# Kernel tuning notes

Hardware: AMD Instinct MI355X
Metric: run time of the kernel (lower is better)

Reference implementation:

```python
"""Hybrid diffusion / flow-matching backbone: DEPTH layers of a parallel-head-group trunk.

Each layer (pre-RMSNorm, adaLN shift/scale/gate from SiLU(cond), plain residual adds):
  x += 1/2 * gate1 * SwiGLU_a(mod(norm(x)))                 (macaron half-step FFN)
  x += gate2 * W_out[ GLA | GatedDeltaNet | S5 ](mod(norm(x)))  (one combined input projection,
       columns partitioned among the three mixers, outputs concatenated into one output projection)
  x += 1/2 * gate3 * SwiGLU_b(mod(norm(x)))                 (macaron half-step FFN)
final RMSNorm.  All mixers are bidirectional: one scan per direction with separate decay/gate
parameters, directions summed.  Context tokens (un-noised prefix) run through the same weights
modulated by c_ctx and read only context; latent tokens start every scan (both directions) from
that direction's final context state.

Inputs:  x_prompt (BATCH, SEQ, D_MODEL) context tokens of new requests;
         x_sample (DEC_BATCH, DEC_SEQ, D_MODEL) noisy latent tokens (grid rows = DEC_SEQ // GRID_W);
         c (DEC_BATCH, D_MODEL) conditioning vectors;
         state_gla (DEC_BATCH, DEPTH, 2, GLA_HEADS, GLA_DK, GLA_DV) cached final context GLA states
         state_gdn (DEC_BATCH, DEPTH, 2, GDN_HEADS, GDN_DK, GDN_DV) cached final context delta-rule states
         state_s5_re / state_s5_im (DEC_BATCH, DEPTH, 2, S5_GROUPS, S5_P) cached final context S5 states
         (axis 2 = direction: 0 forward, 1 backward), then c_ctx and the weights.
Output tuple: (y_prompt (BATCH, SEQ, D_MODEL), y_sample (DEC_BATCH, DEC_SEQ, D_MODEL),
               new_state_gla (BATCH, DEPTH, 2, GLA_HEADS, GLA_DK, GLA_DV),
               new_state_gdn (BATCH, DEPTH, 2, GDN_HEADS, GDN_DK, GDN_DV),
               new_state_s5_re (BATCH, DEPTH, 2, S5_GROUPS, S5_P),
               new_state_s5_im (BATCH, DEPTH, 2, S5_GROUPS, S5_P)).
"""
import math
import jax, jax.numpy as jnp
from jax import lax

D_MODEL = 1024
BATCH = 16
SEQ = 256
DEPTH = 2
DEC_BATCH = 2
DEC_SEQ = 2048

GRID_W = 64
CHUNK = 64
EPS = 1e-6
FFN_DIM = 2816
N_MOD = 9
GLA_HEADS = 4
GLA_DK = 32
GLA_DV = 64
GLA_RANK = 16
GLA_GATE_NORM = 16.0
GDN_HEADS = 4
GDN_DK = 128
GDN_DV = 128
GDN_CONV = 5
S5_GROUPS = 16
S5_CH = 16
S5_P = 64
GLA_W = GLA_HEADS * GLA_DV
GDN_W = GDN_HEADS * GDN_DV
S5_W = S5_GROUPS * S5_CH
MIX_W = GLA_W + GDN_W + S5_W
IN_SIZES = (GLA_HEADS * GLA_DK, GLA_HEADS * GLA_DK, GLA_W, GLA_RANK, GLA_RANK, GLA_W,
            GDN_HEADS * GDN_DK, GDN_HEADS * GDN_DK, GDN_W, GDN_HEADS, GDN_HEADS, GDN_HEADS, GDN_HEADS, GDN_W,
            S5_W)
IN_OFFSETS = tuple(sum(IN_SIZES[:i + 1]) for i in range(len(IN_SIZES) - 1))
IN_W = sum(IN_SIZES)


def _f32(a):
    return a.astype(jnp.float32)


def _rmsnorm(x, w):
    x32 = _f32(x)
    y = x32 * lax.rsqrt(jnp.mean(x32 * x32, axis=-1, keepdims=True) + EPS)
    return y * _f32(w)


def _l2norm(x):
    return x * lax.rsqrt(jnp.sum(x * x, axis=-1, keepdims=True) + EPS)


def _flip(t):
    return jnp.flip(t, axis=1)


def _chunk(t):
    b, n, h, d = t.shape
    return t.reshape(b, n // CHUNK, CHUNK, h, d).transpose(1, 0, 3, 2, 4)


def _unchunk(t):
    n, b, h, c, d = t.shape
    return t.transpose(1, 0, 3, 2, 4).reshape(b, n * c, h, d)


def _swiglu(h, w_gate, w_up, w_down):
    return (jax.nn.silu(h @ _f32(w_gate)) * (h @ _f32(w_up))) @ _f32(w_down)


def _short_conv(x, w, rows):
    b, n, ch = x.shape
    xr = x.reshape(b * rows, n // rows, ch)
    y = lax.conv_general_dilated(xr, _f32(w)[:, None, :], window_strides=(1,),
                                 padding=[(GDN_CONV // 2, GDN_CONV // 2)],
                                 dimension_numbers=('NWC', 'WIO', 'NWC'), feature_group_count=ch)
    return y.reshape(b, n, ch)


def _gla_chunked(q, k, v, log_g, s0):
    qc, kc, vc, gc = (_chunk(t) for t in (q, k, v, log_g))
    bcum = jnp.cumsum(gc, axis=-2)
    incl = jnp.tril(jnp.ones((CHUNK, CHUNK), bool))
    rel = jnp.where(incl[:, :, None], bcum[..., :, None, :] - bcum[..., None, :, :], -jnp.inf)
    att = jnp.einsum('nbhtd,nbhsd,nbhtsd->nbhts', qc, kc, jnp.exp(rel))
    o_intra = jnp.einsum('nbhts,nbhse->nbhte', att, vc)
    q_dec = qc * jnp.exp(bcum)
    k_dec = kc * jnp.exp(bcum[..., -1:, :] - bcum)
    dec_last = jnp.exp(bcum[..., -1, :])

    def step(s, inp):
        qd, kd, vv, dl = inp
        o = jnp.einsum('bhtd,bhde->bhte', qd, s)
        s = dl[..., None] * s + jnp.einsum('bhtd,bhte->bhde', kd, vv)
        return s, o

    s_fin, o_inter = lax.scan(step, s0, (q_dec, k_dec, vc, dec_last))
    return _unchunk(o_inter + o_intra), s_fin


def _gdn_chunked(q, k, v, log_a, beta, s0):
    qc, kc, vc = (_chunk(t) for t in (q, k, v))
    g = jnp.cumsum(_chunk(log_a[..., None])[..., 0], axis=-1)
    bt = _chunk(beta[..., None])[..., 0]
    incl = jnp.tril(jnp.ones((CHUNK, CHUNK), bool))
    strict = jnp.tril(jnp.ones((CHUNK, CHUNK), bool), -1)
    decay = jnp.exp(jnp.where(incl, g[..., :, None] - g[..., None, :], -jnp.inf))
    lmat = jnp.where(strict, decay, 0.0) * jnp.einsum('nbhtd,nbhsd->nbhts', kc, kc) * bt[..., :, None]
    eg = jnp.exp(g)
    rhs = jnp.concatenate([(bt * eg)[..., None] * kc, bt[..., None] * vc], axis=-1)
    sol = lax.linalg.triangular_solve(jnp.eye(CHUNK, dtype=lmat.dtype) + lmat, rhs,
                                      left_side=True, lower=True)
    w, u0 = jnp.split(sol, [kc.shape[-1]], axis=-1)
    qk = jnp.einsum('nbhtd,nbhsd->nbhts', qc, kc) * decay
    k_dec = kc * jnp.exp(g[..., -1:] - g)[..., None]
    eg_last = eg[..., -1]

    def step(s, inp):
        w_c, u0_c, q_c, kd_c, qk_c, eg_c, egl_c = inp
        u = u0_c - jnp.einsum('bhtd,bhde->bhte', w_c, s)
        o = eg_c[..., None] * jnp.einsum('bhtd,bhde->bhte', q_c, s) + jnp.einsum('bhts,bhse->bhte', qk_c, u)
        s = egl_c[..., None, None] * s + jnp.einsum('bhtd,bhte->bhde', kd_c, u)
        return s, o

    s_fin, o = lax.scan(step, s0, (w, u0, qc, k_dec, qk, eg, eg_last))
    return _unchunk(o), s_fin


def _s5_scan(u, lam_re, lam_im, log_step, b_re, b_im, c_re, c_im, h0_re, h0_im):
    lam = lax.complex(_f32(lam_re), _f32(lam_im))
    lam_dt = lam * jnp.exp(_f32(log_step))[:, None]
    lam_bar = jnp.exp(lam_dt)
    b_bar = ((lam_bar - 1.0) / lam)[..., None] * lax.complex(_f32(b_re), _f32(b_im))
    c_mat = lax.complex(_f32(c_re), _f32(c_im))
    bu = jnp.einsum('gpc,bngc->bngp', b_bar, u.astype(jnp.complex64))
    a = jnp.broadcast_to(lam_bar, bu.shape)

    def combine(left, right):
        a_l, b_l = left
        a_r, b_r = right
        return a_r * a_l, a_r * b_l + b_r

    _, h = lax.associative_scan(combine, (a, bu), axis=1)
    n = u.shape[1]
    pos = jnp.arange(1, n + 1, dtype=jnp.float32)[:, None, None]
    h = h + jnp.exp(lam_dt[None] * pos)[None] * lax.complex(_f32(h0_re), _f32(h0_im))[:, None]
    y = jnp.real(jnp.einsum('gcp,bngp->bngc', c_mat, h))
    return y, h[:, -1]


def _token_mix(h, rows, states, p, l):
    st_gla, st_gdn, st_s5_re, st_s5_im = (_f32(s) for s in states)
    b, n, _ = h.shape
    (gq, gk, gv, glr_f, glr_b, gog, dq, dk, dv, da_f, da_b, db_f, db_b, dog, su) = jnp.split(
        h @ _f32(p['w_in'][l]), IN_OFFSETS, axis=-1)

    q = gq.reshape(b, n, GLA_HEADS, GLA_DK) * GLA_DK ** -0.5
    k = gk.reshape(b, n, GLA_HEADS, GLA_DK)
    v = gv.reshape(b, n, GLA_HEADS, GLA_DV)
    o_gla = jnp.zeros((b, n, GLA_HEADS, GLA_DV), jnp.float32)
    fin_gla = []
    for d, lowrank in enumerate((glr_f, glr_b)):
        lg = jax.nn.log_sigmoid(lowrank @ _f32(p['gla_gk_up'][l, d]) + _f32(p['gla_gk_bias'][l, d])) / GLA_GATE_NORM
        lg = lg.reshape(b, n, GLA_HEADS, GLA_DK)
        args = (q, k, v, lg) if d == 0 else tuple(_flip(t) for t in (q, k, v, lg))
        o, s = _gla_chunked(*args, st_gla[:, d])
        o_gla = o_gla + (o if d == 0 else _flip(o))
        fin_gla.append(s)
    o_gla = _rmsnorm(o_gla, p['gla_norm_w'][l]) * jax.nn.silu(gog.reshape(b, n, GLA_HEADS, GLA_DV))
    o_gla = o_gla.reshape(b, n, GLA_W)

    qkv = jax.nn.silu(_short_conv(jnp.concatenate([dq, dk, dv], axis=-1), p['gdn_conv_w'][l], rows))
    q, k, v = jnp.split(qkv, [GDN_HEADS * GDN_DK, 2 * GDN_HEADS * GDN_DK], axis=-1)
    q = _l2norm(q.reshape(b, n, GDN_HEADS, GDN_DK)) * GDN_DK ** -0.5
    k = _l2norm(k.reshape(b, n, GDN_HEADS, GDN_DK))
    v = v.reshape(b, n, GDN_HEADS, GDN_DV)
    o_gdn = jnp.zeros((b, n, GDN_HEADS, GDN_DV), jnp.float32)
    fin_gdn = []
    for d, (a_raw, b_raw) in enumerate(((da_f, db_f), (da_b, db_b))):
        log_a = -jnp.exp(_f32(p['gdn_a_log'][l, d])) * jax.nn.softplus(a_raw + _f32(p['gdn_dt_bias'][l, d]))
        beta = jax.nn.sigmoid(b_raw)
        args = (q, k, v, log_a, beta) if d == 0 else tuple(_flip(t) for t in (q, k, v, log_a, beta))
        o, s = _gdn_chunked(*args, st_gdn[:, d])
        o_gdn = o_gdn + (o if d == 0 else _flip(o))
        fin_gdn.append(s)
    o_gdn = _rmsnorm(o_gdn, p['gdn_norm_w'][l]) * jax.nn.silu(dog.reshape(b, n, GDN_HEADS, GDN_DV))
    o_gdn = o_gdn.reshape(b, n, GDN_W)

    u = su.reshape(b, n, S5_GROUPS, S5_CH)
    y = u * _f32(p['s5_d'][l]).reshape(S5_GROUPS, S5_CH)
    fin_s5 = []
    for d in range(2):
        ud = u if d == 0 else _flip(u)
        yd, hf = _s5_scan(ud, p['s5_lam_re'][l, d], p['s5_lam_im'][l, d], p['s5_log_step'][l, d],
                          p['s5_b_re'][l, d], p['s5_b_im'][l, d], p['s5_c_re'][l, d], p['s5_c_im'][l, d],
                          st_s5_re[:, d], st_s5_im[:, d])
        y = y + (yd if d == 0 else _flip(yd))
        fin_s5.append(hf)
    g = jax.nn.gelu(y.reshape(b, n, S5_W))
    o_s5 = g * jax.nn.sigmoid(g @ _f32(p['s5_w_glu'][l]) + _f32(p['s5_b_glu'][l]))

    out = jnp.concatenate([o_gla, o_gdn, o_s5], axis=-1) @ _f32(p['w_out'][l])
    h_s5 = jnp.stack(fin_s5, axis=1)
    new = (jnp.stack(fin_gla, axis=1), jnp.stack(fin_gdn, axis=1), jnp.real(h_s5), jnp.imag(h_s5))
    return out, new


def _trunk(x, cond, rows, states, p):
    act = x.dtype
    sc = jax.nn.silu(_f32(cond))
    finals = []
    for l in range(DEPTH):
        mod = (sc @ _f32(p['w_ada'][l]) + _f32(p['b_ada'][l]))[:, None, :]
        sh1, sc1, g1, sh2, sc2, g2, sh3, sc3, g3 = jnp.split(mod, N_MOD, axis=-1)
        h = _rmsnorm(x, p['norm_w'][l, 0]) * (1.0 + sc1) + sh1
        x = x + (0.5 * g1 * _swiglu(h, p['ffn_w_gate'][l, 0], p['ffn_w_up'][l, 0], p['ffn_w_down'][l, 0])).astype(act)
        h = _rmsnorm(x, p['norm_w'][l, 1]) * (1.0 + sc2) + sh2
        y, st = _token_mix(h, rows, tuple(s[:, l] for s in states), p, l)
        x = x + (g2 * y).astype(act)
        h = _rmsnorm(x, p['norm_w'][l, 2]) * (1.0 + sc3) + sh3
        x = x + (0.5 * g3 * _swiglu(h, p['ffn_w_gate'][l, 1], p['ffn_w_up'][l, 1], p['ffn_w_down'][l, 1])).astype(act)
        finals.append(st)
    return _rmsnorm(x, p['final_norm_w']).astype(act), finals


def setup_inputs(seed: int = 0) -> dict:
    key = jax.random.key(seed)
    keys = jax.random.split(key, 40)

    def nrm(i, shape, s):
        return jax.random.normal(keys[i], shape, jnp.float32) * s

    def unif(i, shape, lo, hi):
        return jax.random.uniform(keys[i], shape, jnp.float32, minval=lo, maxval=hi)

    L = DEPTH
    dt = jnp.exp(unif(14, (L, 2, GDN_HEADS), math.log(1e-3), math.log(1e-1)))
    n_idx = jnp.arange(S5_P, dtype=jnp.float32)
    return {
        'x_prompt': nrm(0, (BATCH, SEQ, D_MODEL), 1.0),
        'x_sample': nrm(1, (DEC_BATCH, DEC_SEQ, D_MODEL), 1.0),
        'c': nrm(2, (DEC_BATCH, D_MODEL), 1.0),
        'state_gla': nrm(3, (DEC_BATCH, L, 2, GLA_HEADS, GLA_DK, GLA_DV), 0.1),
        'state_gdn': nrm(4, (DEC_BATCH, L, 2, GDN_HEADS, GDN_DK, GDN_DV), 0.1),
        'state_s5_re': nrm(5, (DEC_BATCH, L, 2, S5_GROUPS, S5_P), 0.5),
        'state_s5_im': nrm(6, (DEC_BATCH, L, 2, S5_GROUPS, S5_P), 0.5),
        'c_ctx': nrm(7, (D_MODEL,), 1.0),
        'w_ada': nrm(8, (L, D_MODEL, N_MOD * D_MODEL), D_MODEL ** -0.5),
        'b_ada': nrm(9, (L, N_MOD * D_MODEL), 0.02),
        'norm_w': 1.0 + nrm(10, (L, 3, D_MODEL), 0.05),
        'ffn_w_gate': nrm(11, (L, 2, D_MODEL, FFN_DIM), D_MODEL ** -0.5),
        'ffn_w_up': nrm(12, (L, 2, D_MODEL, FFN_DIM), D_MODEL ** -0.5),
        'ffn_w_down': nrm(13, (L, 2, FFN_DIM, D_MODEL), FFN_DIM ** -0.5),
        'w_in': nrm(15, (L, D_MODEL, IN_W), D_MODEL ** -0.5),
        'gla_gk_up': nrm(16, (L, 2, GLA_RANK, GLA_HEADS * GLA_DK), GLA_RANK ** -0.5),
        'gla_gk_bias': nrm(17, (L, 2, GLA_HEADS * GLA_DK), 0.1),
        'gla_norm_w': 1.0 + nrm(18, (L, GLA_DV), 0.05),
        'gdn_conv_w': nrm(19, (L, GDN_CONV, 2 * GDN_HEADS * GDN_DK + GDN_W), GDN_CONV ** -0.5),
        'gdn_a_log': jnp.log(unif(20, (L, 2, GDN_HEADS), 1.0, 16.0)),
        'gdn_dt_bias': dt + jnp.log(-jnp.expm1(-dt)),
        'gdn_norm_w': 1.0 + nrm(21, (L, GDN_DV), 0.05),
        's5_lam_re': -0.5 + nrm(22, (L, 2, S5_GROUPS, S5_P), 0.01),
        's5_lam_im': math.pi * n_idx + nrm(23, (L, 2, S5_GROUPS, S5_P), 0.01),
        's5_log_step': unif(24, (L, 2, S5_GROUPS), math.log(1e-3), math.log(1e-1)),
        's5_b_re': nrm(25, (L, 2, S5_GROUPS, S5_P, S5_CH), (2 * S5_CH) ** -0.5),
        's5_b_im': nrm(26, (L, 2, S5_GROUPS, S5_P, S5_CH), (2 * S5_CH) ** -0.5),
        's5_c_re': nrm(27, (L, 2, S5_GROUPS, S5_CH, S5_P), (2 * S5_P) ** -0.5),
        's5_c_im': nrm(28, (L, 2, S5_GROUPS, S5_CH, S5_P), (2 * S5_P) ** -0.5),
        's5_d': nrm(29, (L, S5_W), 1.0),
        's5_w_glu': nrm(30, (L, S5_W, S5_W), S5_W ** -0.5),
        's5_b_glu': nrm(31, (L, S5_W), 0.02),
        'w_out': nrm(32, (L, MIX_W, D_MODEL), MIX_W ** -0.5),
        'final_norm_w': 1.0 + nrm(33, (D_MODEL,), 0.05),
    }


def reference(x_prompt, x_sample, c, state_gla, state_gdn, state_s5_re, state_s5_im, c_ctx,
              w_ada, b_ada, norm_w, ffn_w_gate, ffn_w_up, ffn_w_down, w_in,
              gla_gk_up, gla_gk_bias, gla_norm_w, gdn_conv_w, gdn_a_log, gdn_dt_bias, gdn_norm_w,
              s5_lam_re, s5_lam_im, s5_log_step, s5_b_re, s5_b_im, s5_c_re, s5_c_im, s5_d,
              s5_w_glu, s5_b_glu, w_out, final_norm_w):
    p = dict(w_ada=w_ada, b_ada=b_ada, norm_w=norm_w, ffn_w_gate=ffn_w_gate, ffn_w_up=ffn_w_up,
             ffn_w_down=ffn_w_down, w_in=w_in, gla_gk_up=gla_gk_up, gla_gk_bias=gla_gk_bias,
             gla_norm_w=gla_norm_w, gdn_conv_w=gdn_conv_w, gdn_a_log=gdn_a_log, gdn_dt_bias=gdn_dt_bias,
             gdn_norm_w=gdn_norm_w, s5_lam_re=s5_lam_re, s5_lam_im=s5_lam_im, s5_log_step=s5_log_step,
             s5_b_re=s5_b_re, s5_b_im=s5_b_im, s5_c_re=s5_c_re, s5_c_im=s5_c_im, s5_d=s5_d,
             s5_w_glu=s5_w_glu, s5_b_glu=s5_b_glu, w_out=w_out, final_norm_w=final_norm_w)

    b_ctx = x_prompt.shape[0]
    zero_states = (jnp.zeros((b_ctx, DEPTH, 2, GLA_HEADS, GLA_DK, GLA_DV), jnp.float32),
                   jnp.zeros((b_ctx, DEPTH, 2, GDN_HEADS, GDN_DK, GDN_DV), jnp.float32),
                   jnp.zeros((b_ctx, DEPTH, 2, S5_GROUPS, S5_P), jnp.float32),
                   jnp.zeros((b_ctx, DEPTH, 2, S5_GROUPS, S5_P), jnp.float32))
    y_prompt, ctx_finals = _trunk(x_prompt, c_ctx[None, :], 1, zero_states, p)
    new_state_gla = jnp.stack([f[0] for f in ctx_finals], axis=1).astype(state_gla.dtype)
    new_state_gdn = jnp.stack([f[1] for f in ctx_finals], axis=1).astype(state_gdn.dtype)
    new_state_s5_re = jnp.stack([f[2] for f in ctx_finals], axis=1).astype(state_s5_re.dtype)
    new_state_s5_im = jnp.stack([f[3] for f in ctx_finals], axis=1).astype(state_s5_im.dtype)

    rows = x_sample.shape[1] // GRID_W
    y_sample, _ = _trunk(x_sample, c, rows, (state_gla, state_gdn, state_s5_re, state_s5_im), p)
    return (y_prompt, y_sample, new_state_gla, new_state_gdn, new_state_s5_re, new_state_s5_im)
```

## Files before the change

kernel.hip:

```cpp
#include <hip/hip_runtime.h>
#include <cstdio>
#include <cstdint>
#define LAS __attribute__((address_space(3)))
#define GAS __attribute__((address_space(1)))
namespace pg8 {
#define PG8_LAS __attribute__((address_space(3)))
typedef unsigned short bf16_t;
typedef short bf16x8 __attribute__((ext_vector_type(8)));
typedef float f32x4 __attribute__((ext_vector_type(4)));
typedef unsigned u32x4 __attribute__((ext_vector_type(4)));
constexpr int BM = 256, BK = 64, HALF = 128, HTB = HALF * BK * 2  , STAGE_BYTES = 8 * HTB, NXCD = 8, WGM = 8;

__host__ __device__ __forceinline__ int lds_byte(int r, int c) { const int st = (r >> 4) * 2 + (c >> 5), rr = r & 15, cc = c & 31, ob = rr * 64 + cc * 2; return st * 1024 + (ob ^ (((ob >> 9) & 1) << 5)); }
__host__ __device__ __forceinline__ void stage_rc(int b, int& R, int& C) { const int st = b / 1024, sb = b % 1024, swz = sb ^ (((sb >> 9) & 1) << 5); R = (st >> 1) * 16 + swz / 64; C = (st & 1) * 32 + (swz % 64) / 2; }
__host__ __device__ __forceinline__ int perm32(int rho) { const int n = rho >> 4, i = rho & 15; return 8 * (i >> 2) + 4 * n + (i & 3); }

struct Unit { int pm, pn, kh, idx; };
struct Gemm { const bf16_t* A; const bf16_t* Bt; int M, N, K, ld; };

struct StaticOrder {
    int nM, nN, nNr, nwg, G, c;
    __host__ __device__ void init(int M, int N, int G_, int c_, int ksplit = 1, int bn = BM) { nM = M / BM; nNr = N / bn; nN = nNr * ksplit; nwg = nM * nN; G = G_; c = c_; }
    __host__ __device__ bool next(int i, Unit& u) const {
        const long L = (long)i * G + c; if (L >= nwg) return false;
        int wgid = (int)L; { const int q = nwg / NXCD, r = nwg % NXCD, xcd = wgid % NXCD, off = wgid / NXCD; wgid = (xcd < r ? xcd * (q + 1) : r * (q + 1) + (xcd - r) * q) + off; }
        const int nig = WGM * nN, gid = wgid / nig, fm = gid * WGM, gsz = (nM - fm) < WGM ? (nM - fm) : WGM;
        u.pm = fm + ((wgid % nig) % gsz); const int pnr = (wgid % nig) / gsz; u.pn = pnr % nNr; u.kh = pnr / nNr; u.idx = i; return true;
    }
    __device__ __forceinline__ void a_ready(const Unit&) const {}
    __device__ __forceinline__ void done(const Unit&) const {}
};

__device__ __forceinline__ unsigned cvt_pk_bf16(float lo, float hi) { unsigned r; asm volatile("v_cvt_pk_bf16_f32 %0, %1, %2" : "=v"(r) : "v"(lo), "v"(hi)); return r; }
typedef float f32x2 __attribute__((ext_vector_type(2)));
template <class Epi, class Sched, bool ALIGN_EPI = false, bool SP2 = false, bool NB1 = false>
__device__ __forceinline__ void gemm_phase(PG8_LAS unsigned char* lds, const Gemm g, const Sched& S, const Epi& E, const int tid) {
    const int wid = __builtin_amdgcn_readfirstlane(tid >> 6), lane = tid & 63, wr = wid >> 2, wc = wid & 3, fr = lane & 15, fq = lane >> 4;
    const int K = g.K, ld = g.ld, nt = K / BK;
    unsigned voffA[2], voffB[2];
#pragma unroll
    for (int i = 0; i < 2; ++i) { int R, C; stage_rc(tid * 16 + i * 8192, R, C); const int Rb = Epi::PERM ? ((R & ~31) + perm32(R & 31)) : R;
        voffA[i] = (unsigned)(R * ld + C) * 2u; voffB[i] = (unsigned)(Rb * ld + C) * 2u; }
    const size_t kstep = (size_t)(BK * 2);
    const size_t hstep = (size_t)HALF * ld * 2;
    const size_t tstep = 2 * hstep;
    const unsigned ldsw = (unsigned)wid * 1024u;
    const int aoff = lds_byte(wr * 64 + fr, fq * 8), boff = lds_byte(wc * 32 + fr, fq * 8);
#define PG8_SA(b, h) (((b) * 2 + (h)) * HTB)
#define PG8_SB(b, h) ((4 + (b) * 2 + (h)) * HTB)
#define PG8_STAGE(bufoff, gbase, voff) do { _Pragma("unroll") for (int _i = 0; _i < 2; ++_i) \
        __builtin_amdgcn_global_load_lds((const unsigned*)((const char*)(gbase) + (voff)[_i]), (PG8_LAS unsigned*)(lds + (bufoff) + ldsw + _i * 8192), 16, 0, 0); } while (0)
#define PG8_LDA(dst, b, h) do { _Pragma("unroll") for (int m = 0; m < 4; ++m) _Pragma("unroll") for (int k = 0; k < 2; ++k) dst[m][k] = *(const PG8_LAS bf16x8*)(lds + PG8_SA(b, h) + aoff + m * 2048 + k * 1024); } while (0)
#define PG8_LDB(dst, b, h) do { _Pragma("unroll") for (int n = 0; n < 2; ++n) _Pragma("unroll") for (int k = 0; k < 2; ++k) dst[n][k] = *(const PG8_LAS bf16x8*)(lds + PG8_SB(b, h) + boff + n * 2048 + k * 1024); } while (0)
#define PG8_MMA(ai, bj, At, Bt) do { __builtin_amdgcn_s_setprio(1); _Pragma("unroll") for (int m = 0; m < 4; ++m) _Pragma("unroll") for (int n = 0; n < 2; ++n) _Pragma("unroll") for (int k = 0; k < 2; ++k) \
        acc[ai][bj][m][n] = __builtin_amdgcn_mfma_f32_16x16x32_bf16(Bt[n][k], At[m][k], acc[ai][bj][m][n], 0, 0, 0); __builtin_amdgcn_s_setprio(0); } while (0)
#define PG8_WAIT_V(n) asm volatile("s_waitcnt vmcnt(" #n ")" ::: "memory")
#define PG8_WAIT_L(n) asm volatile("s_waitcnt lgkmcnt(" #n ")" ::: "memory")
#define PG8_BAR __builtin_amdgcn_s_barrier()
#define PG8_SCHED __builtin_amdgcn_sched_barrier(0)
    Unit cur, nxt; int ui = 0;
    if (!S.next(0, cur)) return;
    f32x4 acc[2][2][4][2];
#pragma unroll
    for (int a = 0; a < 2; ++a)
#pragma unroll
        for (int b = 0; b < 2; ++b)
#pragma unroll
            for (int m = 0; m < 4; ++m)
#pragma unroll
                for (int n = 0; n < 2; ++n) acc[a][b][m][n] = (f32x4){0.f, 0.f, 0.f, 0.f};
    bf16x8 At[4][2], B0[2][2], B1[2][2];
    const char* cA = (const char*)g.A + (size_t)cur.pm * tstep + (size_t)cur.kh * K * 2; const char* cB = (const char*)g.Bt + (size_t)cur.pn * (NB1 ? hstep : tstep) + (size_t)cur.kh * K * 2;
    S.a_ready(cur);
    if constexpr (SP2) {
        PG8_STAGE(PG8_SB(0, 0), cB, voffB); if constexpr (!NB1) PG8_STAGE(PG8_SB(0, 1), cB + hstep, voffB); PG8_STAGE(PG8_SA(0, 0), cA, voffA); PG8_STAGE(PG8_SA(0, 1), cA + hstep, voffA);
        if (wr == 1) PG8_BAR;
        PG8_WAIT_V(2); PG8_BAR;
        PG8_STAGE(PG8_SB(1, 0), cB + kstep, voffB); PG8_STAGE(PG8_SA(1, 0), cA + kstep, voffA); if constexpr (!NB1) PG8_STAGE(PG8_SB(1, 1), cB + hstep + kstep, voffB);
        if constexpr (NB1) PG8_WAIT_V(4); else PG8_WAIT_V(6);
        PG8_BAR;
    } else {
        PG8_STAGE(PG8_SB(0, 0), cB, voffB); PG8_STAGE(PG8_SA(0, 0), cA, voffA); PG8_STAGE(PG8_SB(0, 1), cB + hstep, voffB); PG8_STAGE(PG8_SA(0, 1), cA + hstep, voffA);
        if (wr == 1) PG8_BAR;
        PG8_WAIT_V(4); PG8_BAR;
        PG8_STAGE(PG8_SB(1, 0), cB + kstep, voffB); PG8_STAGE(PG8_SA(1, 0), cA + kstep, voffA); PG8_STAGE(PG8_SB(1, 1), cB + hstep + kstep, voffB);
        PG8_WAIT_V(6); PG8_BAR;
    }
    for (;;) {
        const bool has_next = S.next(ui + 1, nxt);
        const char* nA = has_next ? (const char*)g.A + (size_t)nxt.pm * tstep + (size_t)nxt.kh * K * 2 : cA; const char* nB = has_next ? (const char*)g.Bt + (size_t)nxt.pn * (NB1 ? hstep : tstep) + (size_t)nxt.kh * K * 2 : cB;
        for (int t = 0; t < nt; t += 2) {
            const bool last = (t == nt - 2);
            const char* a1 = cA + (size_t)(t + 1) * kstep;
            const char* a2 = last ? nA : cA + (size_t)(t + 2) * kstep; const char* b2 = last ? nB : cB + (size_t)(t + 2) * kstep;
            const char* a3 = a2 + kstep; const char* b3 = b2 + kstep;
            if (last && has_next) S.a_ready(nxt);
            if constexpr (SP2) {
            if constexpr (!NB1) {
            PG8_LDB(B0, 0, 0); PG8_LDB(B1, 0, 1); PG8_SCHED; PG8_LDA(At, 0, 0); PG8_STAGE(PG8_SA(1, 1), a1 + hstep, voffA);
            PG8_WAIT_V(8); PG8_WAIT_L(0); PG8_BAR; PG8_MMA(0, 0, At, B0); PG8_MMA(0, 1, At, B1); PG8_BAR; PG8_SCHED;
            PG8_LDA(At, 0, 1); PG8_STAGE(PG8_SB(0, 0), b2, voffB); PG8_STAGE(PG8_SB(0, 1), b2 + hstep, voffB); PG8_STAGE(PG8_SA(0, 0), a2, voffA);
            PG8_WAIT_V(8); PG8_WAIT_L(0); PG8_BAR; PG8_MMA(1, 0, At, B0); PG8_MMA(1, 1, At, B1); PG8_BAR; PG8_SCHED;
            PG8_LDB(B0, 1, 0); PG8_LDB(B1, 1, 1); PG8_SCHED; PG8_LDA(At, 1, 0); PG8_STAGE(PG8_SA(0, 1), a2 + hstep, voffA);
            PG8_WAIT_V(8); PG8_WAIT_L(0); PG8_BAR; PG8_MMA(0, 0, At, B0); PG8_MMA(0, 1, At, B1); PG8_BAR; PG8_SCHED;
            PG8_LDA(At, 1, 1); PG8_STAGE(PG8_SB(1, 0), b3, voffB); PG8_STAGE(PG8_SB(1, 1), b3 + hstep, voffB); PG8_STAGE(PG8_SA(1, 0), a3, voffA);
            PG8_WAIT_V(8); PG8_WAIT_L(0); PG8_BAR; PG8_MMA(1, 0, At, B0); PG8_MMA(1, 1, At, B1); PG8_BAR; PG8_SCHED;
            } else {
            PG8_LDB(B0, 0, 0); PG8_SCHED; PG8_LDA(At, 0, 0); PG8_STAGE(PG8_SA(1, 1), a1 + hstep, voffA);
            PG8_WAIT_V(6); PG8_WAIT_L(0); PG8_BAR; PG8_MMA(0, 0, At, B0); PG8_BAR; PG8_SCHED;
            PG8_LDA(At, 0, 1); PG8_STAGE(PG8_SB(0, 0), b2, voffB); PG8_STAGE(PG8_SA(0, 0), a2, voffA);
            PG8_WAIT_V(6); PG8_WAIT_L(0); PG8_BAR; PG8_MMA(1, 0, At, B0); PG8_BAR; PG8_SCHED;
            PG8_LDB(B0, 1, 0); PG8_SCHED; PG8_LDA(At, 1, 0); PG8_STAGE(PG8_SA(0, 1), a2 + hstep, voffA);
            PG8_WAIT_V(6); PG8_WAIT_L(0); PG8_BAR; PG8_MMA(0, 0, At, B0); PG8_BAR; PG8_SCHED;
            PG8_LDA(At, 1, 1); PG8_STAGE(PG8_SB(1, 0), b3, voffB); PG8_STAGE(PG8_SA(1, 0), a3, voffA);
            PG8_WAIT_V(6); PG8_WAIT_L(0); PG8_BAR; PG8_MMA(1, 0, At, B0); PG8_BAR; PG8_SCHED;
            }
            } else {
            PG8_LDB(B0, 0, 0); PG8_SCHED; PG8_LDA(At, 0, 0); PG8_STAGE(PG8_SA(1, 1), a1 + hstep, voffA);
            PG8_WAIT_L(8); PG8_BAR; PG8_WAIT_L(0); PG8_MMA(0, 0, At, B0); PG8_BAR; PG8_SCHED;
            PG8_LDB(B1, 0, 1); PG8_STAGE(PG8_SB(0, 0), b2, voffB);
            PG8_BAR; PG8_WAIT_L(0); PG8_MMA(0, 1, At, B1); PG8_BAR;
            PG8_LDA(At, 0, 1); PG8_STAGE(PG8_SA(0, 0), a2, voffA);
            PG8_BAR; PG8_WAIT_L(0); PG8_MMA(1, 0, At, B0); PG8_BAR; PG8_SCHED;
            PG8_STAGE(PG8_SB(0, 1), b2 + hstep, voffB);
            PG8_WAIT_V(6); PG8_BAR; PG8_MMA(1, 1, At, B1); PG8_BAR;
            PG8_LDB(B0, 1, 0); PG8_SCHED; PG8_LDA(At, 1, 0); PG8_STAGE(PG8_SA(0, 1), a2 + hstep, voffA);
            PG8_WAIT_L(8); PG8_BAR; PG8_WAIT_L(0); PG8_MMA(0, 0, At, B0); PG8_BAR; PG8_SCHED;
            PG8_LDB(B1, 1, 1); PG8_STAGE(PG8_SB(1, 0), b3, voffB);
            PG8_BAR; PG8_WAIT_L(0); PG8_MMA(0, 1, At, B1); PG8_BAR;
            PG8_LDA(At, 1, 1); PG8_STAGE(PG8_SA(1, 0), a3, voffA);
            PG8_BAR; PG8_WAIT_L(0); PG8_MMA(1, 0, At, B0); PG8_BAR; PG8_SCHED;
            PG8_STAGE(PG8_SB(1, 1), b3 + hstep, voffB);
            PG8_WAIT_V(6); PG8_BAR; PG8_MMA(1, 1, At, B1); PG8_BAR;
            }
        }
        if constexpr (ALIGN_EPI) { if (wr == 0) PG8_BAR; }
        if constexpr (!Epi::AFTER_DRAIN) { E(acc, cur, wr, wc, fr, fq); S.done(cur); }
        if (!has_next) break;
#pragma unroll
        for (int a = 0; a < 2; ++a)
#pragma unroll
            for (int b = 0; b < 2; ++b)
#pragma unroll
                for (int m = 0; m < 4; ++m)
#pragma unroll
                    for (int n = 0; n < 2; ++n) acc[a][b][m][n] = (f32x4){0.f, 0.f, 0.f, 0.f};
        cur = nxt; cA = nA; cB = nB; ++ui;
        if constexpr (ALIGN_EPI) { if (wr == 1) PG8_BAR; }
    }
    PG8_WAIT_V(0);
    if constexpr (!ALIGN_EPI) { if (wr == 0) PG8_BAR; }
    PG8_BAR;
    if constexpr (Epi::AFTER_DRAIN) { E.fused(acc, cur, wr, wc, fr, fq, lds, wid, lane); S.done(cur); }
#undef PG8_SA
#undef PG8_SB
#undef PG8_STAGE
#undef PG8_LDA
#undef PG8_LDB
#undef PG8_MMA
#undef PG8_WAIT_V
#undef PG8_WAIT_L
#undef PG8_BAR
#undef PG8_SCHED
}
}
#define XB_TMO      128
#define XB_XCNT(j)  (256  + 64 * (j))
#define XB_XSUB(j)  (1280 + 64 * (j))
#define XB_XGEN(j)  (2304 + 64 * (j))
#define XB_TOP      3328
#define XB_TOPGEN   3392
#define XCD_BAR_WORDS 3456
#define XB_SPIN_CAP (1u << 18)

__device__ __forceinline__ unsigned xb_ld(unsigned* p)              { return __hip_atomic_load(p, __ATOMIC_RELAXED, __HIP_MEMORY_SCOPE_AGENT); }
__device__ __forceinline__ unsigned xb_add(unsigned* p, unsigned v) { return __hip_atomic_fetch_add(p, v, __ATOMIC_RELAXED, __HIP_MEMORY_SCOPE_AGENT); }
__device__ __forceinline__ unsigned xb_xcc_id() { return (unsigned)__builtin_amdgcn_s_getreg((3 << 11) | 20) & 0xFu; }
#define XB_SPIN(cond, bar) do { unsigned _sp = 0; while (cond) { __builtin_amdgcn_s_sleep(1); \
    if ((++_sp & 255u) == 0u) { if (xb_ld(&(bar)[XB_TMO])) break; if (_sp > XB_SPIN_CAP) { atomicAdd(&(bar)[XB_TMO], 1u); break; } } } } while (0)

struct XcdBarrier {
    unsigned* bar; unsigned x;
    volatile LAS unsigned* st;
};

__device__ __forceinline__ XcdBarrier xcd_barrier_post(unsigned* bar, volatile LAS unsigned* st) {
    XcdBarrier b; b.bar = bar; b.x = xb_xcc_id(); b.st = st;
    if (threadIdx.x == 0) (void)xb_add(&bar[XB_XCNT(b.x)], 1u);
    return b;
}
__device__ __forceinline__ void xcd_barrier_complete(unsigned* bar, unsigned x, unsigned& nloc, unsigned& nx) {
    const unsigned G = gridDim.x * gridDim.y * gridDim.z;
    unsigned sum, cnt, mine, sp = 0u;
    for (;;) {
        sum = 0u; cnt = 0u; mine = 0u;
#pragma unroll
        for (unsigned j = 0; j < 16; ++j) { const unsigned c = xb_ld(&bar[XB_XCNT(j)]); sum += c; cnt += (c > 0u) ? 1u : 0u; mine = (j == x) ? c : mine; }
        if (sum == G) break;
        __builtin_amdgcn_s_sleep(1);
        if ((++sp & 255u) == 0u) { if (xb_ld(&bar[XB_TMO])) break; if (sp > XB_SPIN_CAP) { atomicAdd(&bar[XB_TMO], 1u); break; } }
    }
    nloc = mine > 0u ? mine : 1u; nx = cnt > 0u ? cnt : 1u;
}

__device__ __forceinline__ void xcd_barrier(const XcdBarrier& b) {
    asm volatile("s_waitcnt vmcnt(0)" ::: "memory");
    __syncthreads();
    if (threadIdx.x == 0) {
        unsigned* bar = b.bar;
        __builtin_amdgcn_s_waitcnt(0);
        unsigned nloc = b.st[0], nx = b.st[1];
        if (nloc == 0u) { xcd_barrier_complete(bar, b.x, nloc, nx); b.st[0] = nloc; b.st[1] = nx; }
        const unsigned old = xb_add(&bar[XB_XSUB(b.x)], 1u);
        const unsigned gen = old / nloc;
        if (old + 1u == (gen + 1u) * nloc) {
            __builtin_amdgcn_fence(__ATOMIC_RELEASE, "agent");
            asm volatile("s_waitcnt vmcnt(0)" ::: "memory");
            const unsigned og = xb_add(&bar[XB_TOP], 1u);
            const unsigned tg = og / nx;
            if (og + 1u == (tg + 1u) * nx) xb_add(&bar[XB_TOPGEN], 1u);
            else XB_SPIN(xb_ld(&bar[XB_TOPGEN]) == tg, bar);
            __builtin_amdgcn_fence(__ATOMIC_ACQUIRE, "agent");
            xb_add(&bar[XB_XGEN(b.x)], 1u);
            asm volatile("s_waitcnt vmcnt(0)" ::: "memory");
        } else {
            XB_SPIN(xb_ld(&bar[XB_XGEN(b.x)]) == gen, bar);
            __builtin_amdgcn_fence(__ATOMIC_ACQUIRE, "agent");
            asm volatile("s_waitcnt vmcnt(0)" ::: "memory");
        }
    }
    __syncthreads();
}
typedef unsigned short bf16;
typedef unsigned v4u __attribute__((ext_vector_type(4)));
typedef unsigned v2u __attribute__((ext_vector_type(2)));
typedef float f32x4 __attribute__((ext_vector_type(4)));
typedef float f32x2 __attribute__((ext_vector_type(2)));
constexpr int NWAVES = 8, NTHR = 512;
constexpr int D = 1024, FF = 2816, NGU = 2 * FF, NIN = 3120, NINP = 3328, M = 8192, MCTX = 4096;
constexpr int C_GQ = 0, C_GK = 128, C_GV = 256, C_GLRF = 512, C_GLRB = 528, C_GOG = 544, C_DQ = 800, C_DK = 1312, C_DV = 1824,
              C_DAF = 2336, C_DAB = 2340, C_DBF = 2344, C_DBB = 2348, C_DOG = 2352, C_SU = 2864;
constexpr size_t O_Y = 0, O_SGLA = (size_t)M * D, O_SGDN = O_SGLA + 524288, O_S5RE = O_SGDN + 4194304, O_S5IM = O_S5RE + 65536, O_END = O_S5IM + 65536;
constexpr size_t MiB = 1u << 20;
constexpr size_t WS_CTL = 0, CTL_ZERO_BYTES = 1 * MiB;
constexpr size_t WS_MOD = 1 * MiB;
constexpr size_t WS_WGU = 2 * MiB;
constexpr size_t WS_WD = 26 * MiB;
constexpr size_t WS_WIN = 37 * MiB;
constexpr size_t WS_WOUT = 44 * MiB;
constexpr size_t WS_HN = 46 * MiB;
constexpr size_t WS_PROJ = 62 * MiB;
constexpr size_t WS_H = 62 * MiB;
constexpr size_t WS_GR = 114 * MiB;
constexpr size_t WS_GQ = 146 * MiB;
constexpr size_t WS_GOQ = 178 * MiB;
constexpr size_t WS_OGDN = 194 * MiB;
constexpr size_t WS_HN2 = 210 * MiB;
constexpr size_t WS_OGLA = 226 * MiB;
constexpr size_t WS_YS5 = 242 * MiB;
constexpr size_t WS_GLADS = 258 * MiB;
constexpr size_t WS_GLASC = 266 * MiB;
constexpr size_t WS_GLADV = 274 * MiB;
constexpr size_t WS_S5E = 275 * MiB;
constexpr size_t WS_S5HS = 277 * MiB;
constexpr size_t WS_GEGL = 279 * MiB;
constexpr size_t WS_WGLU = 279 * MiB + 512 * 1024;
constexpr size_t WS_END = 280 * MiB;
constexpr int CW_BAR = 4096;
constexpr size_t WS_SUBBAR = 48 * 1024;
constexpr size_t WS_SS = 64 * 1024;
constexpr size_t WS_CW = WS_MOD + 256 * 1024;
constexpr size_t WS_BGU = WS_MOD + 512 * 1024;
constexpr size_t WS_BIN = WS_BGU + 2 * 3 * 5632 * 4;
constexpr int LDS_BYTES = 152 * 1024;
constexpr int LDS_CTL_OFF = 150 * 1024;

#define RLX_AGENT __ATOMIC_RELAXED, __HIP_MEMORY_SCOPE_AGENT
#if defined(__HIP_DEVICE_COMPILE__)
#define ASSUME_GLOBAL(p) __builtin_assume(!__builtin_amdgcn_is_shared((const void*)(p)) && !__builtin_amdgcn_is_private((const void*)(p)))
#else
#define ASSUME_GLOBAL(p) ((void)0)
#endif
__device__ __forceinline__ unsigned f2bf(float f) { unsigned u = __builtin_bit_cast(unsigned, f); return (u + 0x7fffu + ((u >> 16) & 1u)) >> 16; }
__device__ __forceinline__ unsigned pk2(float lo, float hi) { return f2bf(lo) | (f2bf(hi) << 16); }
__device__ __forceinline__ float bf2f(unsigned short h) { return __builtin_bit_cast(float, (unsigned)h << 16); }
__device__ __forceinline__ float bflo(unsigned u) { return __builtin_bit_cast(float, u << 16); }
__device__ __forceinline__ float bfhi(unsigned u) { return __builtin_bit_cast(float, u & 0xffff0000u); }
__device__ __forceinline__ float siluf(float x) { return x * __builtin_amdgcn_rcpf(1.0f + __expf(-x)); }
__device__ __forceinline__ float sigmf(float x) { return __builtin_amdgcn_rcpf(1.0f + __expf(-x)); }
__device__ __forceinline__ float softplusf(float x) { return fmaxf(x, 0.f) + __logf(1.0f + __expf(-fabsf(x))); }
__device__ __forceinline__ float wave_sum(float v) {
#pragma unroll
    for (int o = 1; o < 64; o <<= 1) v += __shfl_xor(v, o);
    return v;
}

struct Args { const float* in[34]; float* out; unsigned char* ws; int ph_lo, ph_hi; };
__device__ __forceinline__ float lane_read(float v, int src_lane) { return __builtin_bit_cast(float, __builtin_amdgcn_ds_bpermute(src_lane << 2, __builtin_bit_cast(int, v))); }
struct Ctx {
    LAS unsigned char* lds;
    int tid, lane, wave, vb, nb, vb_raw;
    unsigned char* ws; float* out;
    __device__ __forceinline__ unsigned long long ptab(int i) const { const volatile LAS unsigned* p = (const volatile LAS unsigned*)(lds + LDS_CTL_OFF + 256) + 2 * i;
        const unsigned lo = __builtin_amdgcn_readfirstlane(p[0]), hi = __builtin_amdgcn_readfirstlane(p[1]); return ((unsigned long long)hi << 32) | lo; }
    __device__ __forceinline__ const float* inp(int i) const { return (const float*)(GAS const float*)ptab(i); }
    __device__ __forceinline__ float* outp() const { return out; }
    __device__ __forceinline__ float* wsf(size_t off) const { return (float*)(ws + off); }
    __device__ __forceinline__ bf16* wsb(size_t off) const { return (bf16*)(ws + off); }
};
enum { I_XP = 0, I_XS, I_C, I_SGLA, I_SGDN, I_S5RE, I_S5IM, I_CCTX, I_WADA, I_BADA, I_NORMW, I_WG, I_WU, I_WDN, I_WIN, I_GKUP, I_GKB, I_GLANW, I_CONVW, I_ALOG, I_DTB, I_GDNNW,
       I_LRE, I_LIM, I_LSTEP, I_BRE, I_BIM, I_CRE, I_CIM, I_S5D, I_WGLU, I_BGLU, I_WOUT, I_FNW };

struct ChunkInfo { int row0, seq, c, nc, lat, clo, chi, gc0; };
__device__ __forceinline__ ChunkInfo chunk_info(int gc) {
    ChunkInfo ci; ci.row0 = gc * 64;
    if (gc < 64) { ci.seq = gc >> 2; ci.c = gc & 3; ci.nc = 4; ci.lat = 0; ci.clo = ci.seq * 256; ci.chi = ci.clo + 256; ci.gc0 = ci.seq * 4; }
    else { ci.seq = 16 + ((gc - 64) >> 5); ci.c = (gc - 64) & 31; ci.nc = 32; ci.lat = 1; ci.clo = ci.row0; ci.chi = ci.row0 + 64; ci.gc0 = 64 + (ci.seq - 16) * 32; }
    return ci;
}
__device__ __forceinline__ int row_cid(int row) { return row < MCTX ? 0 : 1 + ((row - MCTX) >> 11); }

__device__ __forceinline__ void load16bf(const bf16* p, float (&x)[16]) {
    const v4u a = *(const v4u*)p, b = *(const v4u*)(p + 8);
    x[0] = bflo(a.x); x[1] = bfhi(a.x); x[2] = bflo(a.y); x[3] = bfhi(a.y); x[4] = bflo(a.z); x[5] = bfhi(a.z); x[6] = bflo(a.w); x[7] = bfhi(a.w);
    x[8] = bflo(b.x); x[9] = bfhi(b.x); x[10] = bflo(b.y); x[11] = bfhi(b.y); x[12] = bflo(b.z); x[13] = bfhi(b.z); x[14] = bflo(b.w); x[15] = bfhi(b.w);
}
__device__ __forceinline__ void ph_mod(Ctx& C) {
    LAS float* scond = (LAS float*)C.lds;
    LAS float* red = scond + 3072;
    for (int i = C.tid; i < 3072; i += NTHR) { const int cid = i >> 10, k = i & 1023; const float v = cid == 0 ? C.inp(I_CCTX)[k] : C.inp(I_C)[(cid - 1) * 1024 + k]; scond[i] = siluf(v); }
    __syncthreads();
    const float* wada = C.inp(I_WADA); const float* bada = C.inp(I_BADA);
    for (int unit = C.vb; unit < 288; unit += C.nb) {
        const int l = unit / 144, cb = (unit % 144) * 64, col = cb + C.lane;
        const float* w = wada + (size_t)l * 1024 * 9216 + col;
        float a0 = 0.f, a1 = 0.f, a2 = 0.f; const int k0 = C.wave * 128;
#pragma unroll 8
        for (int k = k0; k < k0 + 128; ++k) { const float wv = w[(size_t)k * 9216]; a0 += scond[k] * wv; a1 += scond[1024 + k] * wv; a2 += scond[2048 + k] * wv; }
        red[(C.wave * 3 + 0) * 64 + C.lane] = a0; red[(C.wave * 3 + 1) * 64 + C.lane] = a1; red[(C.wave * 3 + 2) * 64 + C.lane] = a2;
        __syncthreads();
        if (C.tid < 192) { const int cid = C.tid >> 6, ln = C.tid & 63; float s = bada[l * 9216 + cb + ln];
#pragma unroll
            for (int w8 = 0; w8 < 8; ++w8) s += red[(w8 * 3 + cid) * 64 + ln];
            C.wsf(WS_MOD)[(l * 3 + cid) * 9216 + cb + ln] = s;
            const int chunk = cb >> 10; if (chunk % 3 == 1) { const int inst = chunk / 3, col = (cb & 1023) + ln; C.wsf(WS_CW)[((l * 3 + inst) * 3 + cid) * D + col] = C.inp(I_NORMW)[(l * 3 + inst) * D + col] * (1.f + s); } }
        __syncthreads();
    }
}

template <int MODE>
__device__ __forceinline__ void transpose_item(const float* W, int K, int N, int NPAD, bf16* WT, LAS float* scr, int item, int lane) {
    const int nblk = NPAD / 32, kb = item / nblk, nbk = item % nblk, k0 = 64 * kb, n0 = 32 * nbk;
#pragma unroll 8
    for (int i = 0; i < 32; ++i) { const int kk = 2 * i + (lane >> 5), n = n0 + (lane & 31); scr[kk * 33 + (lane & 31)] = (n < N) ? W[(size_t)(k0 + kk) * N + n] : 0.f; }
    asm volatile("s_waitcnt lgkmcnt(0)" ::: "memory");
    const int c = lane & 7;
#pragma unroll
    for (int j = 0; j < 4; ++j) { const int nn = (lane >> 3) + 8 * j; const LAS float* s = scr + (8 * c) * 33 + nn;
        v4u o; o.x = pk2(s[0 * 33], s[1 * 33]); o.y = pk2(s[2 * 33], s[3 * 33]); o.z = pk2(s[4 * 33], s[5 * 33]); o.w = pk2(s[6 * 33], s[7 * 33]);
        const int n = n0 + nn; const int row = MODE == 0 ? n : (MODE == 1 ? 8 * (n >> 2) + (n & 3) : 8 * (n >> 2) + 4 + (n & 3));
        *(v4u*)(WT + (size_t)row * K + k0 + 8 * c) = o; }
    asm volatile("s_waitcnt lgkmcnt(0)" ::: "memory");
}
__device__ __forceinline__ void ph_wconv(Ctx& C, int l) {
    LAS float* scr = (LAS float*)(C.lds + C.wave * 8448);
    const int gw = C.vb * NWAVES + C.wave, NGW = C.nb * NWAVES;
    constexpr int I_G = 16 * 88, I_D = 44 * 32, I_IN = 16 * 104, I_O = 16 * 32, I_GL = 4 * 8;
    constexpr int NITEMS = 4 * I_G + 2 * I_D + I_IN + I_O + I_GL;
    for (int it = gw; it < NITEMS; it += NGW) {
        int r = it;
        if (r < 4 * I_G) { const int j = r / (2 * I_G), gu = (r / I_G) & 1; r %= I_G;
            const float* W = C.inp(gu ? I_WU : I_WG) + (size_t)(l * 2 + j) * D * FF; bf16* WT = C.wsb(WS_WGU) + (size_t)j * NGU * D;
            if (gu) transpose_item<2>(W, D, FF, FF, WT, scr, r, C.lane); else transpose_item<1>(W, D, FF, FF, WT, scr, r, C.lane); continue; }
        r -= 4 * I_G;
        if (r < 2 * I_D) { const int j = r / I_D; r %= I_D; transpose_item<0>(C.inp(I_WDN) + (size_t)(l * 2 + j) * FF * D, FF, D, D, C.wsb(WS_WD) + (size_t)j * D * FF, scr, r, C.lane); continue; }
        r -= 2 * I_D;
        if (r < I_IN) { transpose_item<0>(C.inp(I_WIN) + (size_t)l * D * NIN, D, NIN, NINP, C.wsb(WS_WIN), scr, r, C.lane); continue; }
        r -= I_IN;
        if (r < I_O) { transpose_item<0>(C.inp(I_WOUT) + (size_t)l * D * D, D, D, D, C.wsb(WS_WOUT), scr, r, C.lane); continue; }
        r -= I_O;
        transpose_item<0>(C.inp(I_WGLU) + (size_t)l * 65536, 256, 256, 256, C.wsb(WS_WGLU), scr, r, C.lane);
    }
}

__device__ __forceinline__ void ph_bias(Ctx& C, int l) {
    const int gw = C.vb * NWAVES + C.wave, NGW = C.nb * NWAVES, lane = C.lane;
    const float* MOD = C.wsf(WS_MOD);
    for (int part = 0; part < 3; ++part) {
        const int inst = part == 0 ? 0 : (part == 1 ? 2 : 1), nrows = part < 2 ? NGU : NINP;
        const bf16* W = part < 2 ? C.wsb(WS_WGU) + (size_t)part * NGU * D : C.wsb(WS_WIN);
        float* out = part < 2 ? C.wsf(WS_BGU) + (size_t)part * 3 * NGU : C.wsf(WS_BIN);
        float sh[3][16];
#pragma unroll
        for (int cid = 0; cid < 3; ++cid)
#pragma unroll
            for (int k = 0; k < 4; ++k) { const f32x4 v = *(const f32x4*)(MOD + (l * 3 + cid) * 9216 + (inst * 3) * D + lane * 16 + 4 * k); sh[cid][4 * k] = v.x; sh[cid][4 * k + 1] = v.y; sh[cid][4 * k + 2] = v.z; sh[cid][4 * k + 3] = v.w; }
        for (int n = gw; n < nrows; n += NGW) { float w[16]; load16bf(W + (size_t)n * D + lane * 16, w);
            float a0 = 0.f, a1 = 0.f, a2 = 0.f;
#pragma unroll
            for (int k = 0; k < 16; ++k) { a0 += w[k] * sh[0][k]; a1 += w[k] * sh[1][k]; a2 += w[k] * sh[2][k]; }
            a0 = wave_sum(a0); a1 = wave_sum(a1); a2 = wave_sum(a2);
            if (lane == 0) { out[n] = a0; out[nrows + n] = a1; out[2 * nrows + n] = a2; } }
    }
}
__device__ __forceinline__ void ph_xb0(Ctx& C) {
    const int gw = C.vb * NWAVES + C.wave, NGW = C.nb * NWAVES;
    const float* x0 = C.inp(I_XP); const float* x1 = C.inp(I_XS); bf16* HN = C.wsb(WS_HN); float* SS = (float*)(C.ws + WS_SS); const float* CW = C.wsf(WS_CW);
    for (int m = gw; m < M; m += NGW) {
        const int cid = row_cid(m); const float* xr = m < MCTX ? x0 + (size_t)m * D : x1 + (size_t)(m - MCTX) * D; const float* cw = CW + cid * D;
        float ss = 0.f;
#pragma unroll
        for (int j = 0; j < 4; ++j) { const int c0 = C.lane * 4 + 256 * j; const f32x4 v = *(const f32x4*)(xr + c0), w4 = *(const f32x4*)(cw + c0);
            ss += (v.x * v.x + v.y * v.y) + (v.z * v.z + v.w * v.w);
            v2u o; o.x = pk2(v.x * w4.x, v.y * w4.y); o.y = pk2(v.z * w4.z, v.w * w4.w); *(v2u*)(HN + (size_t)m * D + c0) = o; }
        ss = wave_sum(ss); if (C.lane == 0) SS[m] = ss;
    }
}
__device__ __forceinline__ void ph_final(Ctx& C) {
    const int gw = C.vb * NWAVES + C.wave, NGW = C.nb * NWAVES;
    const float* nw = C.inp(I_FNW);
    for (int m = gw; m < M; m += NGW) {
        float* xr = C.outp() + (size_t)m * D;
        f32x4 v[4]; float ss = 0.f;
#pragma unroll
        for (int j = 0; j < 4; ++j) { v[j] = *(const f32x4*)(xr + C.lane * 4 + 256 * j); ss += (v[j].x * v[j].x + v[j].y * v[j].y) + (v[j].z * v[j].z + v[j].w * v[j].w); }
        const float rstd = 1.0f / sqrtf(wave_sum(ss) * (1.f / D) + 1e-6f);
#pragma unroll
        for (int j = 0; j < 4; ++j) { const int c0 = C.lane * 4 + 256 * j; const f32x4 w4 = *(const f32x4*)(nw + c0);
            f32x4 o; o.x = v[j].x * rstd * w4.x; o.y = v[j].y * rstd * w4.y; o.z = v[j].z * rstd * w4.z; o.w = v[j].w * rstd * w4.w; *(f32x4*)(xr + c0) = o; }
    }
}

namespace pg8 {
struct EpiGU {
    static constexpr bool PERM = true, AFTER_DRAIN = false;
    bf16_t* Hout; const PG8_LAS float* ep;
    __device__ __forceinline__ void operator()(const f32x4 (&acc)[2][2][4][2], const Unit& u, int wr, int wc, int fr, int fq) const {
        const int row0 = u.pm * BM + wr * 64 + fr, hcol0 = u.pn * 128 + wc * 16 + 4 * fq;
        const PG8_LAS float* e = ep + u.idx * 512;
        f32x4 bg[2], bu[2];
#pragma unroll
        for (int bj = 0; bj < 2; ++bj) { bg[bj] = *(const PG8_LAS f32x4*)(e + 256 + wc * 32 + 8 * fq + bj * HALF); bu[bj] = *(const PG8_LAS f32x4*)(e + 256 + wc * 32 + 8 * fq + bj * HALF + 4); }
#pragma unroll
        for (int ai = 0; ai < 2; ++ai)
#pragma unroll
            for (int m = 0; m < 4; ++m) { const int rl = wr * 64 + fr + ai * HALF + m * 16; const float rs = e[rl]; bf16_t* rowp = Hout + (size_t)(u.pm * BM + rl) * FF + hcol0;
#pragma unroll
                for (int bj = 0; bj < 2; ++bj) { const f32x4 g = acc[ai][bj][m][0] * rs + bg[bj], uu = acc[ai][bj][m][1] * rs + bu[bj];
                    v2u w; w.x = cvt_pk_bf16(siluf(g[0]) * uu[0], siluf(g[1]) * uu[1]); w.y = cvt_pk_bf16(siluf(g[2]) * uu[2], siluf(g[3]) * uu[3]);
                    *(v2u*)(rowp + bj * 64) = w; } }
    }
};
template <bool NB1> struct EpiRes {
    static constexpr bool PERM = false, AFTER_DRAIN = false;
    const float* base0; const float* base1; float* X; bf16_t* XB; float* SS; const float* cw; const float* gate; float scale;
    __device__ __forceinline__ void operator()(const f32x4 (&acc)[2][2][4][2], const Unit& u, int wr, int wc, int fr, int fq) const {
        const int row0 = u.pm * BM + wr * 64 + fr, col0 = u.pn * (NB1 ? HALF : BM) + wc * 32 + 4 * fq; constexpr int NBJ = NB1 ? 1 : 2;
        const int cid = u.pm < 16 ? 0 : 1 + ((u.pm - 16) >> 3);
        f32x4 gv[2][2], cv[2][2];
#pragma unroll
        for (int bj = 0; bj < NBJ; ++bj)
#pragma unroll
            for (int n = 0; n < 2; ++n) { gv[bj][n] = *(const f32x4*)(gate + cid * 9216 + col0 + bj * HALF + n * 16) * scale; cv[bj][n] = cw ? *(const f32x4*)(cw + cid * D + col0 + bj * HALF + n * 16) : (f32x4){0.f, 0.f, 0.f, 0.f}; }
#pragma unroll
        for (int ai = 0; ai < 2; ++ai)
#pragma unroll
            for (int m = 0; m < 4; ++m) { const int row = row0 + ai * HALF + m * 16;
                const float* bp = (row < MCTX ? base0 + (size_t)row * D : base1 + (size_t)(row - MCTX) * D) + col0; float* xp = X + (size_t)row * D + col0; float ss = 0.f;
#pragma unroll
                for (int bj = 0; bj < NBJ; ++bj)
#pragma unroll
                    for (int n = 0; n < 2; ++n) { const f32x4 xn = *(const f32x4*)(bp + bj * HALF + n * 16) + gv[bj][n] * acc[ai][bj][m][n]; *(f32x4*)(xp + bj * HALF + n * 16) = xn;
                        if (cw) { ss += (xn[0] * xn[0] + xn[1] * xn[1]) + (xn[2] * xn[2] + xn[3] * xn[3]); const f32x4 y = xn * cv[bj][n];
                            v2u o; o.x = cvt_pk_bf16(y[0], y[1]); o.y = cvt_pk_bf16(y[2], y[3]); *(v2u*)(XB + (size_t)row * D + col0 + bj * HALF + n * 16) = o; } }
                if (cw) { ss += __shfl_xor(ss, 16); ss += __shfl_xor(ss, 32); if (fq == 0) atomicAdd(SS + row, ss); } }
    }
};
struct EpiProj {
    static constexpr bool PERM = true, AFTER_DRAIN = false;
    bf16_t* O; int ldc; const PG8_LAS float* ep;
    __device__ __forceinline__ void operator()(const f32x4 (&acc)[2][2][4][2], const Unit& u, int wr, int wc, int fr, int fq) const {
        const int col0 = u.pn * BM + wc * 32 + 8 * fq;
        const PG8_LAS float* e = ep + u.idx * 512;
        f32x4 b0[2], b1[2];
#pragma unroll
        for (int bj = 0; bj < 2; ++bj) { b0[bj] = *(const PG8_LAS f32x4*)(e + 256 + wc * 32 + 8 * fq + bj * HALF); b1[bj] = *(const PG8_LAS f32x4*)(e + 256 + wc * 32 + 8 * fq + bj * HALF + 4); }
#pragma unroll
        for (int ai = 0; ai < 2; ++ai)
#pragma unroll
            for (int m = 0; m < 4; ++m) { const int rl = wr * 64 + fr + ai * HALF + m * 16; const float rs = e[rl]; bf16_t* rowp = O + (size_t)(u.pm * BM + rl) * ldc + col0;
#pragma unroll
                for (int bj = 0; bj < 2; ++bj) { const f32x4 v0 = acc[ai][bj][m][0] * rs + b0[bj], v1 = acc[ai][bj][m][1] * rs + b1[bj];
                    u32x4 w; w.x = cvt_pk_bf16(v0[0], v0[1]); w.y = cvt_pk_bf16(v0[2], v0[3]); w.z = cvt_pk_bf16(v1[0], v1[1]); w.w = cvt_pk_bf16(v1[2], v1[3]);
                    *(u32x4*)(rowp + bj * HALF) = w; } }
    }
};
}

__device__ __forceinline__ void lds8bf(const LAS bf16* p, float (&x)[8]) {
    const v4u a = *(const LAS v4u*)p;
    x[0] = bflo(a.x); x[1] = bfhi(a.x); x[2] = bflo(a.y); x[3] = bfhi(a.y); x[4] = bflo(a.z); x[5] = bfhi(a.z); x[6] = bflo(a.w); x[7] = bfhi(a.w);
}

typedef short bf16x8 __attribute__((ext_vector_type(8)));
#define MFMA16(a, b, c) __builtin_amdgcn_mfma_f32_16x16x32_bf16((a), (b), (c), 0, 0, 0)
__device__ __forceinline__ int t128_off(int row, int col) { return row * 256 + (((col >> 3) ^ (row & 15)) << 4) + (col & 7) * 2; }
__device__ __forceinline__ int t64_off(int row, int col) { return row * 128 + (((col >> 3) ^ ((row >> 1) & 7)) << 4) + (col & 7) * 2; }
__device__ __forceinline__ int lo64(int lane, int ks) { const int r = lane & 15, q = lane >> 4; return r * 128 + (((4 * ks + q) ^ ((r >> 1) & 7)) << 4); }
__device__ __forceinline__ int lo128(int lane, int ks) { const int r = lane & 15, q = lane >> 4; return r * 256 + (((4 * ks + q) ^ r) << 4); }
__device__ __forceinline__ bf16x8 frag128(const LAS unsigned char* T, int r0, int k0, int lane) { return *(const LAS bf16x8*)(T + r0 * 256 + lo128(lane, k0 >> 5)); }
__device__ __forceinline__ bf16x8 frag64(const LAS unsigned char* T, int r0, int k0, int lane) { return *(const LAS bf16x8*)(T + r0 * 128 + lo64(lane, k0 >> 5)); }

__device__ __forceinline__ void gdn_inverse_blk(LAS unsigned char* Lb, int L0off, int TKoff, const LAS float* SG, int tid) {
    const int d = tid >> 8, tl = tid & 255, wl = __builtin_amdgcn_readfirstlane(tl >> 6), lane = tid & 63, q = lane >> 4, c = lane & 15;
    const LAS float* Lm = (const LAS float*)(Lb + L0off + d * 16384);
    LAS float* Tf = (LAS float*)(Lb + TKoff + d * 16384);
    {
        const LAS float* Ld = Lm + (wl * 16) * 64 + wl * 16; float x[16];
#pragma unroll
        for (int i = 0; i < 16; ++i) { float a = (i == c) ? 1.f : 0.f;
#pragma unroll
            for (int j = 0; j < i; ++j) a -= Ld[i * 64 + j] * x[j];
            x[i] = a; }
#pragma unroll
        for (int i = 0; i < 16; ++i) Tf[(wl * 16 + i) * 64 + wl * 16 + c] = x[i]; }
    __syncthreads();
#pragma unroll
    for (int dist = 1; dist < 4; ++dist) {
        if (wl + dist < 4) { const int j = wl, i = wl + dist;
            f32x4 P = {0.f, 0.f, 0.f, 0.f};
            for (int k = j; k < i; ++k) {
#pragma unroll
                for (int ks = 0; ks < 4; ++ks) P = __builtin_amdgcn_mfma_f32_16x16x4f32(Lm[(i * 16 + c) * 64 + k * 16 + 4 * ks + q], Tf[(k * 16 + 4 * ks + q) * 64 + j * 16 + c], P, 0, 0, 0); }
            f32x4 T = {0.f, 0.f, 0.f, 0.f};
#pragma unroll
            for (int ks = 0; ks < 4; ++ks) T = __builtin_amdgcn_mfma_f32_16x16x4f32(-Tf[(i * 16 + c) * 64 + i * 16 + 4 * q + ks], P[ks], T, 0, 0, 0);
#pragma unroll
            for (int r = 0; r < 4; ++r) Tf[(i * 16 + 4 * q + r) * 64 + j * 16 + c] = T[r]; }
        __syncthreads();
    }
    float vals[16];
#pragma unroll
    for (int k = 0; k < 16; ++k) { const int idx = tl + 256 * k, u = idx >> 6, v = idx & 63; vals[k] = ((v >> 4) <= (u >> 4)) ? Tf[u * 64 + v] : 0.f; }
    __syncthreads();
    LAS unsigned char* TK = Lb + TKoff + d * 16384; LAS unsigned char* TV = TK + 8192;
#pragma unroll
    for (int k = 0; k < 16; ++k) { const int idx = tl + 256 * k, u = idx >> 6, v = idx & 63, t = d ? 63 - u : u, sidx = d ? 63 - v : v;
        const float sv = SG[128 + d * 64 + sidx], sk = sv * SG[256 + d * 64 + sidx];
        *(LAS bf16*)(TK + t64_off(t, sidx)) = (bf16)f2bf(vals[k] * sk); *(LAS bf16*)(TV + t64_off(t, sidx)) = (bf16)f2bf(vals[k] * sv); }
}

__device__ __forceinline__ void gdn_prep_item(Ctx& C, int l, int gc, int h) {
    LAS unsigned char* L = C.lds;
    constexpr int QB = 0, KB = 16384, KT = 32768, VT = 49152, L0 = 65536, L1 = 81920, WT = 65536, UT = 81920, QKM0 = 98304, TK0 = 114688, SGO = 147456;
    LAS float* SG = (LAS float*)(L + SGO);
    const ChunkInfo ci = chunk_info(gc);
    int tid = C.tid; asm volatile("" : "+v"(tid));
    const int lane = tid & 63, w = C.wave, q = lane >> 4, c = lane & 15;
    const bf16* PROJ = C.wsb(WS_PROJ);
    {
        const int t = tid >> 3, sub = tid & 7, d0 = sub * 16, row = ci.row0 + t;
        const float* cwb = C.inp(I_CONVW) + (size_t)l * 5 * 1536 + h * 128 + d0;
        float msk[5]; int rcl[5];
#pragma unroll
        for (int j = 0; j < 5; ++j) { const int r = row + j - 2; msk[j] = (r >= ci.clo && r < ci.chi) ? 1.f : 0.f; rcl[j] = r < ci.clo ? ci.clo : (r >= ci.chi ? ci.chi - 1 : r); }
        v4u xa[5][2], xb[5][2];
#define GP_LOAD(X, which) { _Pragma("unroll") for (int j = 0; j < 5; ++j) { const bf16* pr = PROJ + (size_t)rcl[j] * NINP + C_DQ + (which) * 512 + h * 128 + d0; X[j][0] = *(const v4u*)pr; X[j][1] = *(const v4u*)(pr + 8); } }
#define GP_REDUCE(X, which) { float ax[16]; \
            _Pragma("unroll") for (int i = 0; i < 16; ++i) ax[i] = 0.f; \
            _Pragma("unroll") for (int j = 0; j < 5; ++j) { const float m = msk[j]; const float* cw = cwb + j * 1536 + (which) * 512; \
                _Pragma("unroll") for (int hc = 0; hc < 2; ++hc) { const v4u x = X[j][hc]; const f32x4 w0 = *(const f32x4*)(cw + 8 * hc), w1 = *(const f32x4*)(cw + 8 * hc + 4); \
                    ax[8 * hc + 0] += m * bflo(x.x) * w0.x; ax[8 * hc + 1] += m * bfhi(x.x) * w0.y; ax[8 * hc + 2] += m * bflo(x.y) * w0.z; ax[8 * hc + 3] += m * bfhi(x.y) * w0.w; \
                    ax[8 * hc + 4] += m * bflo(x.z) * w1.x; ax[8 * hc + 5] += m * bfhi(x.z) * w1.y; ax[8 * hc + 6] += m * bflo(x.w) * w1.z; ax[8 * hc + 7] += m * bfhi(x.w) * w1.w; } } \
            float ss = 0.f; \
            _Pragma("unroll") for (int i = 0; i < 16; ++i) { ax[i] = siluf(ax[i]); ss += ax[i] * ax[i]; } \
            ss += lane_read(ss, lane ^ 1); ss += lane_read(ss, lane ^ 2); ss += lane_read(ss, lane ^ 4); \
            const float sc = (which) == 0 ? 0.08838834764831845f * __builtin_amdgcn_rsqf(ss + 1e-6f) : ((which) == 1 ? __builtin_amdgcn_rsqf(ss + 1e-6f) : 1.0f); \
            _Pragma("unroll") for (int i = 0; i < 16; ++i) ax[i] *= sc; \
            if ((which) < 2) { _Pragma("unroll") for (int hc = 0; hc < 2; ++hc) { const int off = t * 256 + (((2 * sub + hc) ^ (t & 15)) << 4); \
                    v4u a; a.x = pk2(ax[8 * hc], ax[8 * hc + 1]); a.y = pk2(ax[8 * hc + 2], ax[8 * hc + 3]); a.z = pk2(ax[8 * hc + 4], ax[8 * hc + 5]); a.w = pk2(ax[8 * hc + 6], ax[8 * hc + 7]); \
                    *(LAS v4u*)(L + ((which) ? KB : QB) + off) = a; } } \
            if ((which) > 0) { _Pragma("unroll") for (int i = 0; i < 16; ++i) *(LAS bf16*)(L + ((which) == 1 ? KT : VT) + t64_off(d0 + i, t)) = (bf16)f2bf(ax[i]); } }
        GP_LOAD(xa, 0) GP_LOAD(xb, 1)
        GP_REDUCE(xa, 0)
        GP_LOAD(xa, 2)
        GP_REDUCE(xb, 1)
        GP_REDUCE(xa, 2)
#undef GP_LOAD
#undef GP_REDUCE
    }
    if (tid < 128) {
        const int d = tid >> 6, t = tid & 63; const bf16* pr = PROJ + (size_t)(ci.row0 + t) * NINP;
        const float a_raw = bf2f(pr[(d ? C_DAB : C_DAF) + h]), b_raw = bf2f(pr[(d ? C_DBB : C_DBF) + h]);
        const float la = -__expf(C.inp(I_ALOG)[(l * 2 + d) * 4 + h]) * softplusf(a_raw + C.inp(I_DTB)[(l * 2 + d) * 4 + h]);
        float ps = la;
#pragma unroll
        for (int off = 1; off < 64; off <<= 1) { const float v = lane_read(ps, t >= off ? t - off : t); if (t >= off) ps += v; }
        const float tot = lane_read(ps, 63), g = d ? (tot - ps + la) : ps;
        SG[d * 64 + t] = g; SG[128 + d * 64 + t] = sigmf(b_raw); SG[256 + d * 64 + t] = __expf(g); SG[384 + d * 64 + t] = __expf(tot - g);
        if (t == 0) SG[512 + d] = __expf(tot); }
    __syncthreads();
    {
        int lane = C.lane; asm volatile("" : "+v"(lane)); const int q = lane >> 4, c = lane & 15;
        const int mt = w & 3; const bool isq = w >= 4;
        f32x4 acc[4];
#pragma unroll
        for (int nt = 0; nt < 4; ++nt) acc[nt] = (f32x4){0.f, 0.f, 0.f, 0.f};
#pragma unroll
        for (int ks = 0; ks < 4; ++ks) { const bf16x8 a = frag128(L + (isq ? QB : KB), mt * 16, ks * 32, lane);
#pragma unroll
            for (int nt = 0; nt < 4; ++nt) acc[nt] = MFMA16(a, frag128(L + KB, nt * 16, ks * 32, lane), acc[nt]); }
#pragma unroll
        for (int nt = 0; nt < 4; ++nt)
#pragma unroll
            for (int r = 0; r < 4; ++r) { const int t = mt * 16 + 4 * q + r, s = nt * 16 + c; const float v = acc[nt][r];
                const float e0 = (s <= t) ? __expf(SG[t] - SG[s]) : 0.f, e1 = (s >= t) ? __expf(SG[64 + t] - SG[64 + s]) : 0.f;
                if (!isq) { ((LAS float*)(L + L0))[t * 64 + s] = (s < t) ? SG[128 + t] * e0 * v : 0.f; ((LAS float*)(L + L1))[(63 - t) * 64 + (63 - s)] = (s > t) ? SG[192 + t] * e1 * v : 0.f; }
                else { *(LAS bf16*)(L + QKM0 + t64_off(t, s)) = (bf16)f2bf(e0 * v); *(LAS bf16*)(L + QKM0 + 8192 + t64_off(t, s)) = (bf16)f2bf(e1 * v); } }
    }
    __syncthreads();
    gdn_inverse_blk(L, L0, TK0, SG, tid);
    __syncthreads();
    for (int d = 0; d < 2; ++d) {
        const int pid = (gc * 4 + h) * 2 + d;
        const LAS unsigned char* TKd = L + TK0 + d * 16384; const LAS unsigned char* TVd = TKd + 8192; const LAS unsigned char* QKMd = L + QKM0 + d * 8192;
        {
            int lane = C.lane; asm volatile("" : "+v"(lane)); const int q = lane >> 4, c = lane & 15;
            f32x4 aw[4], au[4];
#pragma unroll
            for (int nt = 0; nt < 4; ++nt) { aw[nt] = (f32x4){0.f, 0.f, 0.f, 0.f}; au[nt] = (f32x4){0.f, 0.f, 0.f, 0.f}; }
#pragma unroll
            for (int ks = 0; ks < 2; ++ks) { const bf16x8 ak = frag64(L + KT, w * 16, ks * 32, lane), av = frag64(L + VT, w * 16, ks * 32, lane);
#pragma unroll
                for (int nt = 0; nt < 4; ++nt) { aw[nt] = MFMA16(ak, frag64(TKd, nt * 16, ks * 32, lane), aw[nt]); au[nt] = MFMA16(av, frag64(TVd, nt * 16, ks * 32, lane), au[nt]); } }
#pragma unroll
            for (int nt = 0; nt < 4; ++nt)
#pragma unroll
                for (int r = 0; r < 4; ++r) { const int dd = w * 16 + 4 * q + r, i = nt * 16 + c;
                    *(LAS bf16*)(L + WT + t64_off(dd, i)) = (bf16)f2bf(aw[nt][r]); *(LAS bf16*)(L + UT + t64_off(dd, i)) = (bf16)f2bf(au[nt][r]); }
#pragma unroll
            for (int it = 0; it < 2; ++it) { const int idx = tid + it * NTHR, a = idx >> 3, ch = idx & 7, off = a * 128 + ((ch ^ ((a >> 1) & 7)) << 4);
                const v4u x = *(const LAS v4u*)(L + KT + off); const LAS float* cd = SG + 384 + d * 64 + ch * 8;
                v4u o; o.x = pk2(bflo(x.x) * cd[0], bfhi(x.x) * cd[1]); o.y = pk2(bflo(x.y) * cd[2], bfhi(x.y) * cd[3]); o.z = pk2(bflo(x.z) * cd[4], bfhi(x.z) * cd[5]); o.w = pk2(bflo(x.w) * cd[6], bfhi(x.w) * cd[7]);
                *(LAS v4u*)(L + KB + off) = o; }
        }
        __syncthreads();
        {
            int lane = C.lane; asm volatile("" : "+v"(lane)); const int q = lane >> 4, c = lane & 15;
            bf16x8 bq[4][2];
#pragma unroll
            for (int nt = 0; nt < 4; ++nt)
#pragma unroll
                for (int ks = 0; ks < 2; ++ks) bq[nt][ks] = frag64(QKMd, nt * 16, ks * 32, lane);
            f32x4 ao[4], al[4];
#pragma unroll
            for (int nt = 0; nt < 4; ++nt) { ao[nt] = (f32x4){0.f, 0.f, 0.f, 0.f}; al[nt] = (f32x4){0.f, 0.f, 0.f, 0.f}; }
#pragma unroll
            for (int ks = 0; ks < 2; ++ks) { const bf16x8 a1 = frag64(L + WT, w * 16, ks * 32, lane), a2 = frag64(L + UT, w * 16, ks * 32, lane);
#pragma unroll
                for (int nt = 0; nt < 4; ++nt) { ao[nt] = MFMA16(a1, bq[nt][ks], ao[nt]); al[nt] = MFMA16(a2, bq[nt][ks], al[nt]); } }
            bf16* goq = C.wsb(WS_GOQ) + (size_t)pid * 8192; bf16* ogdn = C.wsb(WS_OGDN) + ((size_t)d * M + ci.row0) * 512 + h * 128 + w * 16 + 4 * q;
#pragma unroll
            for (int nt = 0; nt < 4; ++nt) { const int i = nt * 16 + c; const float egi = SG[256 + d * 64 + i];
                const v2u qv = *(const LAS v2u*)(L + QB + t128_off(i, w * 16 + 4 * q));
                v2u o; o.x = pk2(egi * bflo(qv.x) - ao[nt][0], egi * bfhi(qv.x) - ao[nt][1]); o.y = pk2(egi * bflo(qv.y) - ao[nt][2], egi * bfhi(qv.y) - ao[nt][3]);
                *(v2u*)(goq + ((nt * 4 + (w >> 1)) * 64 + q * 16 + c) * 8 + 4 * (w & 1)) = o;
                v2u ol_; ol_.x = pk2(al[nt][0], al[nt][1]); ol_.y = pk2(al[nt][2], al[nt][3]); *(v2u*)(ogdn + (size_t)i * 512) = ol_; }
        }
#ifndef NO_RQ
        {
            int lane = C.lane; asm volatile("" : "+v"(lane)); const int q = lane >> 4, c = lane & 15;
            f32x4 ar[8], aq2[8];
#pragma unroll
            for (int nt = 0; nt < 8; ++nt) { ar[nt] = (f32x4){0.f, 0.f, 0.f, 0.f}; aq2[nt] = (f32x4){0.f, 0.f, 0.f, 0.f}; }
#pragma unroll
            for (int ks = 0; ks < 2; ++ks) { const bf16x8 a1 = frag64(L + WT, w * 16, ks * 32, lane), a2 = frag64(L + KB, w * 16, ks * 32, lane);
#pragma unroll
                for (int nt = 0; nt < 8; ++nt) { ar[nt] = MFMA16(a1, frag64(L + KB, nt * 16, ks * 32, lane), ar[nt]); aq2[nt] = MFMA16(a2, frag64(L + UT, nt * 16, ks * 32, lane), aq2[nt]); } }
            bf16* gr = C.wsb(WS_GR) + (size_t)pid * 16384; bf16* gq = C.wsb(WS_GQ) + (size_t)pid * 16384;
#pragma unroll
            for (int nt = 0; nt < 8; ++nt) { v2u o; o.x = pk2(-ar[nt][0], -ar[nt][1]); o.y = pk2(-ar[nt][2], -ar[nt][3]);
                *(v2u*)(gr + ((nt * 4 + (w >> 1)) * 64 + q * 16 + c) * 8 + 4 * (w & 1)) = o;
                v2u p; p.x = pk2(aq2[nt][0], aq2[nt][1]); p.y = pk2(aq2[nt][2], aq2[nt][3]);
                *(v2u*)(gq + ((nt * 8 + w) * 64 + lane) * 4) = p; }
        }
#endif
        if (tid == 0) C.wsf(WS_GEGL)[pid] = SG[512 + d];
        __syncthreads();
    }
}

struct ScanQo { v2u qv[8]; v2u ol[4]; float egl; };
__device__ __forceinline__ void gl16(v4u& d, const void* p) { asm volatile("global_load_dwordx4 %0, %1, off" : "=v"(d) : "v"(p) : "memory"); }
__device__ __forceinline__ void gl8(v2u& d, const void* p) { asm volatile("global_load_dwordx2 %0, %1, off" : "=v"(d) : "v"(p) : "memory"); }
template <int IMM> __device__ __forceinline__ void gl8s(v2u& d, unsigned voff, const void* sbase) { asm volatile("global_load_dwordx2 %0, %1, %2 offset:%3" : "=v"(d) : "v"(voff), "s"(sbase), "i"(IMM) : "memory"); }
__device__ __forceinline__ void gl4(float& d, const void* p) { asm volatile("global_load_dword %0, %1, off" : "=v"(d) : "v"(p) : "memory"); }
__device__ __forceinline__ void gdn_scan_unit(Ctx& C, int l, int seq, int h, int d, bool dry) {
    LAS unsigned char* L = C.lds;
    const int tid = C.tid, lane = C.lane, w = C.wave, q = lane >> 4, c = lane & 15;
    const int lat = seq >= 16, nc = lat ? 32 : 4, gc0 = lat ? 64 + (seq - 16) * 32 : seq * 4;
    const unsigned char* GRb = (const unsigned char*)C.wsb(WS_GR); const unsigned char* GOQb = (const unsigned char*)C.wsb(WS_GOQ);
    const bf16* GQp = C.wsb(WS_GQ); const float* GEGL = C.wsf(WS_GEGL); bf16* OG = C.wsb(WS_OGDN);
    f32x4 acc[8];
#pragma unroll
    for (int mt = 0; mt < 8; ++mt) acc[mt] = (f32x4){0.f, 0.f, 0.f, 0.f};
    if (lat) { const float* sp = C.inp(I_SGDN) + ((((size_t)(seq - 16) * 2 + l) * 2 + d) * 4 + h) * 16384 + w * 16 + c;
#pragma unroll
        for (int mt = 0; mt < 8; ++mt)
#pragma unroll
            for (int r = 0; r < 4; ++r) acc[mt][r] = sp[(size_t)(mt * 16 + 4 * q + r) * 128]; }
    asm volatile("s_waitcnt vmcnt(0)" ::: "memory");
#define SC_GC(n) (gc0 + (d ? nc - 1 - ((n) < nc ? (n) : nc - 1) : ((n) < nc ? (n) : nc - 1)))
#define SC_DMA(n) { const int pid_ = (SC_GC(n) * 4 + h) * 2 + d; LAS unsigned char* Bn_ = L + ((n) % 3) * 49152 + w * 1024; _Pragma("unroll") for (int k = 0; k < 6; ++k) \
        __builtin_amdgcn_global_load_lds((const unsigned*)(k < 4 ? GRb + (size_t)pid_ * 32768 + (k * NTHR + tid) * 16 : GOQb + (size_t)pid_ * 16384 + ((k - 4) * NTHR + tid) * 16), (LAS unsigned*)(Bn_ + k * 8192), 16, 0, 0); }
#define SC_WAIT_QO(Q, N) asm volatile("s_waitcnt vmcnt(" #N ")" : "+v"(Q.qv[0]), "+v"(Q.qv[1]), "+v"(Q.qv[2]), "+v"(Q.qv[3]), "+v"(Q.qv[4]), "+v"(Q.qv[5]), "+v"(Q.qv[6]), "+v"(Q.qv[7]), \
        "+v"(Q.ol[0]), "+v"(Q.ol[1]), "+v"(Q.ol[2]), "+v"(Q.ol[3]), "+v"(Q.egl) :: "memory");
#define SC_LOAD_QO(Q, n) { const int gc_ = SC_GC(n), pid_ = (gc_ * 4 + h) * 2 + d; \
        { const unsigned vo_ = (unsigned)(((w * 8) * 64 + lane) * 8); const void* sb_ = (const void*)(GQp + (size_t)pid_ * 16384); asm volatile("s_nop 4" ::: "memory"); \
          gl8s<0>(Q.qv[0], vo_, sb_); gl8s<512>(Q.qv[1], vo_, sb_); gl8s<1024>(Q.qv[2], vo_, sb_); gl8s<1536>(Q.qv[3], vo_, sb_); gl8s<2048>(Q.qv[4], vo_, sb_); gl8s<2560>(Q.qv[5], vo_, sb_); gl8s<3072>(Q.qv[6], vo_, sb_); gl8s<3584>(Q.qv[7], vo_, sb_); } \
        const bf16* op_ = OG + ((size_t)d * M + gc_ * 64 + c) * 512 + h * 128 + w * 16 + 4 * q; \
        _Pragma("unroll") for (int nt = 0; nt < 4; ++nt) gl8(Q.ol[nt], op_ + (size_t)nt * 16 * 512); gl4(Q.egl, GEGL + pid_); }
#define SC_STEP(n, Q) { const int gc_s = SC_GC(n); const LAS unsigned char* B = L + ((n) % 3) * 49152; \
        bf16x8 sb[4]; \
        _Pragma("unroll") for (int ks = 0; ks < 4; ++ks) { v4u p_; p_.x = pk2(acc[2 * ks][0], acc[2 * ks][1]); p_.y = pk2(acc[2 * ks][2], acc[2 * ks][3]); p_.z = pk2(acc[2 * ks + 1][0], acc[2 * ks + 1][1]); p_.w = pk2(acc[2 * ks + 1][2], acc[2 * ks + 1][3]); sb[ks] = __builtin_bit_cast(bf16x8, p_); } \
        SC_WAIT_QO(Q, 33) \
        f32x4 oacc[4]; \
        _Pragma("unroll") for (int nt = 0; nt < 4; ++nt) { oacc[nt][0] = bflo(Q.ol[nt].x); oacc[nt][1] = bfhi(Q.ol[nt].x); oacc[nt][2] = bflo(Q.ol[nt].y); oacc[nt][3] = bfhi(Q.ol[nt].y); } \
        _Pragma("unroll") for (int mt = 0; mt < 8; ++mt) { const float e_ = Q.egl; acc[mt][0] = e_ * acc[mt][0] + bflo(Q.qv[mt].x); acc[mt][1] = e_ * acc[mt][1] + bfhi(Q.qv[mt].x); acc[mt][2] = e_ * acc[mt][2] + bflo(Q.qv[mt].y); acc[mt][3] = e_ * acc[mt][3] + bfhi(Q.qv[mt].y); } \
        SC_LOAD_QO(Q, (n) + 2) \
        SC_DMA((n) + 2) \
        bf16* op_s = OG + ((size_t)d * M + gc_s * 64 + c) * 512 + h * 128 + w * 16 + 4 * q; \
        { v2u ost_[4]; \
          _Pragma("unroll") for (int hb = 0; hb < 2; ++hb) { bf16x8 f_[8]; \
            _Pragma("unroll") for (int i_ = 0; i_ < 8; ++i_) f_[i_] = *(const LAS bf16x8*)(B + 32768 + ((hb * 8 + i_) * 64 + lane) * 16); \
            __builtin_amdgcn_sched_barrier(0); \
            _Pragma("unroll") for (int n2 = 0; n2 < 2; ++n2) { const int nt = hb * 2 + n2; f32x4 o_ = oacc[nt]; \
                _Pragma("unroll") for (int ks = 0; ks < 4; ++ks) o_ = MFMA16(sb[ks], f_[n2 * 4 + ks], o_); \
                if (dry) o_ = oacc[nt]; ost_[nt].x = pk2(o_[0], o_[1]); ost_[nt].y = pk2(o_[2], o_[3]); } \
            __builtin_amdgcn_sched_barrier(0); } \
          _Pragma("unroll") for (int nt = 0; nt < 4; ++nt) *(v2u*)(op_s + (size_t)nt * 16 * 512) = ost_[nt]; } \
        _Pragma("unroll") for (int hb = 0; hb < 4; ++hb) { bf16x8 f_[8]; \
          _Pragma("unroll") for (int i_ = 0; i_ < 8; ++i_) f_[i_] = *(const LAS bf16x8*)(B + ((hb * 8 + i_) * 64 + lane) * 16); \
          __builtin_amdgcn_sched_barrier(0); \
          _Pragma("unroll") for (int m2 = 0; m2 < 2; ++m2) { f32x4 a_ = acc[hb * 2 + m2]; \
              _Pragma("unroll") for (int ks = 0; ks < 4; ++ks) a_ = MFMA16(f_[m2 * 4 + ks], sb[ks], a_); \
              acc[hb * 2 + m2] = a_; } \
          __builtin_amdgcn_sched_barrier(0); } \
        asm volatile("s_waitcnt vmcnt(27) lgkmcnt(0)" ::: "memory"); __builtin_amdgcn_s_barrier(); asm volatile("" ::: "memory"); }
    ScanQo q0, q1;
    SC_LOAD_QO(q0, 0) SC_LOAD_QO(q1, 1) SC_DMA(0) SC_DMA(1)
    SC_WAIT_QO(q0, 0) SC_WAIT_QO(q1, 0)
    asm volatile("s_waitcnt vmcnt(0) lgkmcnt(0)" ::: "memory"); __builtin_amdgcn_s_barrier(); asm volatile("" ::: "memory");
#pragma unroll 1
    for (int cc = 0; cc < nc; cc += 2) { SC_STEP(cc, q0) SC_STEP(cc + 1, q1) }
#undef SC_GC
#undef SC_DMA
#undef SC_WAIT_QO
#undef SC_LOAD_QO
#undef SC_STEP
    asm volatile("s_waitcnt vmcnt(0) lgkmcnt(0)" ::: "memory");
    if (!lat && !dry) { float* sp = C.outp() + O_SGDN + ((((size_t)seq * 2 + l) * 2 + d) * 4 + h) * 16384 + w * 16 + c;
#pragma unroll
        for (int mt = 0; mt < 8; ++mt)
#pragma unroll
            for (int r = 0; r < 4; ++r) sp[(size_t)(mt * 16 + 4 * q + r) * 128] = acc[mt][r]; }
    __syncthreads();
}
__device__ __forceinline__ int t32_off(int row, int col) { return row * 64 + (((col >> 3) ^ ((row >> 2) & 3)) << 4) + (col & 7) * 2; }
__device__ __forceinline__ bf16x8 frag32(const LAS unsigned char* T, int r0, int lane) { const int r = lane & 15, q = lane >> 4; return *(const LAS bf16x8*)(T + (r0 + r) * 64 + ((q ^ ((r >> 2) & 3)) << 4)); }
constexpr int GL_BC = 0, GL_TOT = 16384, GL_VT = 16896, GL_T0 = 25088;
__device__ __forceinline__ void gla_gates(Ctx& C, int l, const ChunkInfo& ci, int h, const bf16* PROJ) {
    LAS float* BC = (LAS float*)(C.lds + GL_BC); LAS float* TOT = (LAS float*)(C.lds + GL_TOT);
    int lane = C.lane; asm volatile("" : "+v"(lane)); const int w = C.wave, t = lane;
    const bf16* pr = PROJ + (size_t)(ci.row0 + t) * NINP;
#pragma unroll
    for (int d = 0; d < 2; ++d) { float lr[16]; load16bf(pr + (d ? C_GLRB : C_GLRF), lr);
        const float* up = C.inp(I_GKUP) + (size_t)(l * 2 + d) * 16 * 128 + h * 32 + w * 4; const float* bias = C.inp(I_GKB) + (l * 2 + d) * 128 + h * 32 + w * 4;
#pragma unroll
        for (int e = 0; e < 4; ++e) { float z = bias[e];
#pragma unroll
            for (int r = 0; r < 16; ++r) z += lr[r] * up[r * 128 + e];
            const float lg = (fminf(z, 0.f) - __logf(1.0f + __expf(-fabsf(z)))) * (1.0f / 16.0f);
            float ps = lg;
#pragma unroll
            for (int off = 1; off < 64; off <<= 1) { const float v = lane_read(ps, t >= off ? t - off : t); if (t >= off) ps += v; }
            const float tot = lane_read(ps, 63);
            BC[(d * 64 + t) * 32 + w * 4 + e] = d ? (tot - ps + lg) : ps;
            if (t == 0) TOT[d * 32 + w * 4 + e] = tot; } }
}
__device__ __forceinline__ void gla_load_vt(Ctx& C, const ChunkInfo& ci, int h, const bf16* PROJ) {
    const int t = C.tid >> 3, e8 = (C.tid & 7) * 8; float v[8];
    { const v4u a = *(const v4u*)(PROJ + (size_t)(ci.row0 + t) * NINP + C_GV + h * 64 + e8); v[0] = bflo(a.x); v[1] = bfhi(a.x); v[2] = bflo(a.y); v[3] = bfhi(a.y); v[4] = bflo(a.z); v[5] = bfhi(a.z); v[6] = bflo(a.w); v[7] = bfhi(a.w); }
#pragma unroll
    for (int i = 0; i < 8; ++i) *(LAS bf16*)(C.lds + GL_VT + t64_off(e8 + i, t)) = (bf16)f2bf(v[i]);
}
__device__ __forceinline__ void gla_prep_item(Ctx& C, int l, int gc, int h) {
    const ChunkInfo ci = chunk_info(gc); const bf16* PROJ = C.wsb(WS_PROJ);
    LAS float* BC = (LAS float*)(C.lds + GL_BC); LAS float* TOT = (LAS float*)(C.lds + GL_TOT);
    LAS unsigned char* KHT = C.lds + GL_T0;
    const v2u kv = *(const v2u*)(PROJ + (size_t)(ci.row0 + (C.tid >> 3)) * NINP + C_GK + h * 32 + (C.tid & 7) * 4);
    gla_gates(C, l, ci, h, PROJ); gla_load_vt(C, ci, h, PROJ);
    __syncthreads();
    { const int t = C.tid >> 3, dk4 = (C.tid & 7) * 4;
      const float k4[4] = {bflo(kv.x), bfhi(kv.x), bflo(kv.y), bfhi(kv.y)};
#pragma unroll
      for (int d = 0; d < 2; ++d)
#pragma unroll
          for (int e = 0; e < 4; ++e) *(LAS bf16*)(KHT + d * 4096 + t64_off(dk4 + e, t)) = (bf16)f2bf(k4[e] * __expf(TOT[d * 32 + dk4 + e] - BC[(d * 64 + t) * 32 + dk4 + e])); }
    __syncthreads();
    { int lane = C.lane; asm volatile("" : "+v"(lane)); const int q = lane >> 4, c = lane & 15, w = C.wave, d = w >> 2, mt = (w >> 1) & 1, nt0 = (w & 1) * 2;
      const int pid = (gc * 4 + h) * 2 + d; float* ds = C.wsf(WS_GLADS) + (size_t)pid * 2048;
      f32x4 acc[2] = {{0.f, 0.f, 0.f, 0.f}, {0.f, 0.f, 0.f, 0.f}};
#pragma unroll
      for (int ks = 0; ks < 2; ++ks) { const bf16x8 a = frag64(KHT + d * 4096, mt * 16, ks * 32, lane);
#pragma unroll
          for (int n = 0; n < 2; ++n) acc[n] = MFMA16(a, frag64(C.lds + GL_VT, (nt0 + n) * 16, ks * 32, lane), acc[n]); }
#pragma unroll
      for (int n = 0; n < 2; ++n)
#pragma unroll
          for (int r = 0; r < 4; ++r) ds[(mt * 16 + 4 * q + r) * 64 + (nt0 + n) * 16 + c] = acc[n][r];
      if (C.tid < 64) { const int dd = C.tid >> 5, dk = C.tid & 31; C.wsf(WS_GLADV)[((gc * 4 + h) * 2 + dd) * 32 + dk] = __expf(TOT[dd * 32 + dk]); } }
    __syncthreads();
}
struct S5Par { double lbr, lbi; float bre[16], bim[16]; };
__device__ __forceinline__ void s5_setup(Ctx& C, int l, int d, int g, int p, S5Par& P) {
    const int gi = (l * 2 + d) * 16 + g;
    const double lre = (double)C.inp(I_LRE)[gi * 64 + p], lim = (double)C.inp(I_LIM)[gi * 64 + p];
    const double step = (double)__expf(C.inp(I_LSTEP)[gi]);
    const double a = lre * step, ang = lim * step;
    const double ea = 1.0 + a * (1.0 + a * (0.5 + a * (1.0 / 6 + a * (1.0 / 24 + a * (1.0 / 120 + a * (1.0 / 720 + a * (1.0 / 5040 + a * (1.0 / 40320 + a * (1.0 / 362880)))))))));
    const double TWO_PI = 6.283185307179586476925286766559, INV_TWO_PI = 0.15915494309189533576888376337251;
    const double kk = rint(ang * INV_TWO_PI); const double r = (ang - kk * TWO_PI) * 0.125, r2 = r * r;
    double sn = r * (1.0 + r2 * (-1.0 / 6 + r2 * (1.0 / 120 + r2 * (-1.0 / 5040 + r2 * (1.0 / 362880 + r2 * (-1.0 / 39916800 + r2 * (1.0 / 6227020800.0)))))));
    double cs = 1.0 + r2 * (-0.5 + r2 * (1.0 / 24 + r2 * (-1.0 / 720 + r2 * (1.0 / 40320 + r2 * (-1.0 / 3628800 + r2 * (1.0 / 479001600.0 + r2 * (-1.0 / 87178291200.0)))))));
#pragma unroll
    for (int n = 0; n < 3; ++n) { const double s2 = 2.0 * sn * cs, c2 = cs * cs - sn * sn; sn = s2; cs = c2; }
    P.lbr = ea * cs; P.lbi = ea * sn;
    const double nr = P.lbr - 1.0, ni = P.lbi, den = lre * lre + lim * lim;
    double rden = (double)__builtin_amdgcn_rcpf((float)den); rden = rden * (2.0 - den * rden); rden = rden * (2.0 - den * rden);
    const float cfr = (float)((nr * lre + ni * lim) * rden), cfi = (float)((ni * lre - nr * lim) * rden);
    const float* br = C.inp(I_BRE) + ((size_t)gi * 64 + p) * 16; const float* bi = C.inp(I_BIM) + ((size_t)gi * 64 + p) * 16;
#pragma unroll
    for (int ch = 0; ch < 16; ++ch) { P.bre[ch] = cfr * br[ch] - cfi * bi[ch]; P.bim[ch] = cfr * bi[ch] + cfi * br[ch]; }
}
constexpr int S5_BB = 0, S5_CB = 8192, S5_BUT = 12288, S5_HT = S5_BUT + 8 * 8448;
__device__ __forceinline__ void s5_write_bb(const S5Par& P, LAS unsigned char* BB, int p) {
    v4u z = {0u, 0u, 0u, 0u}; v4u r0, r1, i0, i1;
    r0.x = pk2(P.bre[0], P.bre[1]); r0.y = pk2(P.bre[2], P.bre[3]); r0.z = pk2(P.bre[4], P.bre[5]); r0.w = pk2(P.bre[6], P.bre[7]);
    r1.x = pk2(P.bre[8], P.bre[9]); r1.y = pk2(P.bre[10], P.bre[11]); r1.z = pk2(P.bre[12], P.bre[13]); r1.w = pk2(P.bre[14], P.bre[15]);
    i0.x = pk2(P.bim[0], P.bim[1]); i0.y = pk2(P.bim[2], P.bim[3]); i0.z = pk2(P.bim[4], P.bim[5]); i0.w = pk2(P.bim[6], P.bim[7]);
    i1.x = pk2(P.bim[8], P.bim[9]); i1.y = pk2(P.bim[10], P.bim[11]); i1.z = pk2(P.bim[12], P.bim[13]); i1.w = pk2(P.bim[14], P.bim[15]);
    LAS v4u* rr = (LAS v4u*)(BB + p * 64); rr[0] = r0; rr[1] = r1; rr[2] = z; rr[3] = z;
    LAS v4u* ri = (LAS v4u*)(BB + (64 + p) * 64); ri[0] = i0; ri[1] = i1; ri[2] = z; ri[3] = z;
}
__device__ __forceinline__ bf16x8 s5_load_uf(const bf16* PROJ, int gc, int g, int tb, int lane) {
    const int q = lane >> 4, c = lane & 15; bf16x8 uf = {0, 0, 0, 0, 0, 0, 0, 0};
    if (q < 2) uf = *(const bf16x8*)(PROJ + (size_t)(gc * 64 + tb + c) * NINP + C_SU + g * 16 + 8 * q);
    return uf;
}
__device__ __forceinline__ void s5_bu_quarter(bf16x8 uf, const LAS unsigned char* BB, LAS float* BUT, int lane) {
    const int q = lane >> 4, c = lane & 15;
    bf16x8 bf[8];
#pragma unroll
    for (int nt = 0; nt < 8; ++nt) bf[nt] = *(const LAS bf16x8*)(BB + (nt * 16 + c) * 64 + q * 16);
#pragma unroll
    for (int nt = 0; nt < 8; ++nt) { f32x4 acc = {0.f, 0.f, 0.f, 0.f}; acc = MFMA16(bf[nt], uf, acc);
        *(LAS f32x4*)(BUT + c * 132 + nt * 16 + 4 * q) = acc; }
    asm volatile("s_waitcnt lgkmcnt(0)" ::: "memory");
}
__device__ __forceinline__ void s5_prep_blk(Ctx& C, int l, int bi) {
    const int gd = bi & 31, g = gd >> 1, d = gd & 1, cg = bi >> 5, p = C.lane;
    LAS unsigned char* BB = C.lds + S5_BB; LAS float* BUT = (LAS float*)(C.lds + S5_BUT + C.wave * 8448);
    const bf16* PROJ = C.wsb(WS_PROJ); float* S5E = C.wsf(WS_S5E);
    S5Par P; s5_setup(C, l, d, g, p, P);
    if (C.wave == 0) s5_write_bb(P, BB, p);
    __syncthreads();
    const float lbr = (float)P.lbr, lbi = (float)P.lbi;
    bf16x8 ufr[2][4];
#pragma unroll
    for (int j = 0; j < 2; ++j)
#pragma unroll
        for (int qq = 0; qq < 4; ++qq) ufr[j][qq] = s5_load_uf(PROJ, cg * 16 + C.wave * 2 + j, g, d ? 48 - 16 * qq : 16 * qq, p);
#pragma unroll
    for (int j = 0; j < 2; ++j) { const int gc = cg * 16 + C.wave * 2 + j; const size_t item = (size_t)(gc * 16 + g) * 2 + d;
        float hr = 0.f, hi = 0.f;
#pragma unroll
        for (int qq = 0; qq < 4; ++qq) { const int tb = d ? 48 - 16 * qq : 16 * qq;
            s5_bu_quarter(ufr[j][qq], BB, BUT, p);
#pragma unroll
            for (int ii = 0; ii < 16; ++ii) { const int tl = d ? 15 - ii : ii; const float br = BUT[tl * 132 + p], bi2 = BUT[tl * 132 + 64 + p];
                const float nr = lbr * hr - lbi * hi + br, ni = lbr * hi + lbi * hr + bi2; hr = nr; hi = ni; }
            asm volatile("s_waitcnt lgkmcnt(0)" ::: "memory"); }
        S5E[item * 128 + p] = hr; S5E[item * 128 + 64 + p] = hi; }
    __syncthreads();
}
__device__ __forceinline__ void ph_prep(Ctx& C, int l) {
    for (int it = C.vb; it < 256; it += C.nb) gdn_prep_item(C, l, 64 + (it >> 2), it & 3);
    for (int it = C.vb; it < 512; it += C.nb) gla_prep_item(C, l, it >> 2, it & 3);
    for (int bi = C.vb; bi < 256; bi += C.nb) s5_prep_blk(C, l, bi);
}

__device__ __forceinline__ void gla_scan_unit(Ctx& C, int l, int seq, int h, int d) {
    const int tid = C.tid; const int lat = seq >= 16, nc = lat ? 32 : 4, gc0 = lat ? 64 + (seq - 16) * 32 : seq * 4;
    const int dk = tid >> 4, e0 = (tid & 15) * 4;
    float* GLASC = C.wsf(WS_GLASC); const float* GLADS = C.wsf(WS_GLADS); const float* GLADV = C.wsf(WS_GLADV);
    f32x4 s = {0.f, 0.f, 0.f, 0.f};
    if (lat) s = *(const f32x4*)(C.inp(I_SGLA) + (((((size_t)(seq - 16) * 2 + l) * 2 + d) * 4 + h) * 32 + dk) * 64 + e0);
    for (int c0 = 0; c0 < nc; c0 += 4) {
        float dv[4]; f32x4 ds[4];
#pragma unroll
        for (int k = 0; k < 4; ++k) { const int cc = c0 + k, gc = gc0 + (d ? nc - 1 - cc : cc), pid = (gc * 4 + h) * 2 + d; dv[k] = GLADV[pid * 32 + dk]; ds[k] = *(const f32x4*)(GLADS + (size_t)pid * 2048 + dk * 64 + e0); }
#pragma unroll
        for (int k = 0; k < 4; ++k) { const int cc = c0 + k, gc = gc0 + (d ? nc - 1 - cc : cc), pid = (gc * 4 + h) * 2 + d;
            *(f32x4*)(GLASC + (size_t)pid * 2048 + dk * 64 + e0) = s; s = s * dv[k] + ds[k]; } }
    if (!lat) *(f32x4*)(C.outp() + O_SGLA + (((((size_t)seq * 2 + l) * 2 + d) * 4 + h) * 32 + dk) * 64 + e0) = s;
}
__device__ __forceinline__ void s5_scan_unit(Ctx& C, int l, int unit) {
    const int d = unit & 1, g = (unit >> 1) & 15, seq = unit >> 5, p = C.lane;
    const int lat = seq >= 16, nc = lat ? 32 : 4, gc0 = lat ? 64 + (seq - 16) * 32 : seq * 4;
    const float* S5E = C.wsf(WS_S5E); float* S5HS = C.wsf(WS_S5HS);
    S5Par P; s5_setup(C, l, d, g, p, P);
    double pr = P.lbr, pi = P.lbi;
#pragma unroll
    for (int n = 0; n < 6; ++n) { const double r2 = pr * pr - pi * pi, i2 = 2.0 * pr * pi; pr = r2; pi = i2; }
    const float l64r = (float)pr, l64i = (float)pi;
    float hr = 0.f, hi = 0.f;
    if (lat) { const size_t o = ((((size_t)(seq - 16) * 2 + l) * 2 + d) * 16 + g) * 64 + p; hr = C.inp(I_S5RE)[o]; hi = C.inp(I_S5IM)[o]; }
    for (int c0 = 0; c0 < nc; c0 += 4) {
        float er[4], ei[4];
#pragma unroll
        for (int k = 0; k < 4; ++k) { const int cc = c0 + k, gc = gc0 + (d ? nc - 1 - cc : cc); const size_t item = (size_t)(gc * 16 + g) * 2 + d; er[k] = S5E[item * 128 + p]; ei[k] = S5E[item * 128 + 64 + p]; }
#pragma unroll
        for (int k = 0; k < 4; ++k) { const int cc = c0 + k, gc = gc0 + (d ? nc - 1 - cc : cc); const size_t item = (size_t)(gc * 16 + g) * 2 + d;
            S5HS[item * 128 + p] = hr; S5HS[item * 128 + 64 + p] = hi;
            const float nr = l64r * hr - l64i * hi + er[k], ni = l64r * hi + l64i * hr + ei[k]; hr = nr; hi = ni; } }
    if (!lat) { const size_t o = ((((size_t)seq * 2 + l) * 2 + d) * 16 + g) * 64 + p; C.outp()[O_S5RE + o] = hr; C.outp()[O_S5IM + o] = hi; }
}
__device__ __forceinline__ void gla_out_item(Ctx& C, int l, int gc, int h) {
    const ChunkInfo ci = chunk_info(gc); const bf16* PROJ = C.wsb(WS_PROJ);
    LAS float* BC = (LAS float*)(C.lds + GL_BC);
    LAS unsigned char* QT = C.lds + GL_T0;
    LAS unsigned char* KT = QT + 8192;
    LAS unsigned char* SCT = KT + 8192;
    LAS unsigned char* AM = SCT + 8192;
    v2u qv, kv; f32x4 scv[2];
    { const int t = C.tid >> 3, dk4 = (C.tid & 7) * 4; const bf16* pr = PROJ + (size_t)(ci.row0 + t) * NINP;
      qv = *(const v2u*)(pr + C_GQ + h * 32 + dk4); kv = *(const v2u*)(pr + C_GK + h * 32 + dk4);
      const int dk = C.tid >> 4, e4 = (C.tid & 15) * 4;
#pragma unroll
      for (int d = 0; d < 2; ++d) scv[d] = *(const f32x4*)(C.wsf(WS_GLASC) + (size_t)((gc * 4 + h) * 2 + d) * 2048 + dk * 64 + e4); }
    gla_gates(C, l, ci, h, PROJ); gla_load_vt(C, ci, h, PROJ);
    __syncthreads();
    { const int t = C.tid >> 3, dk4 = (C.tid & 7) * 4;
      const float q4[4] = {bflo(qv.x), bfhi(qv.x), bflo(qv.y), bfhi(qv.y)}, k4[4] = {bflo(kv.x), bfhi(kv.x), bflo(kv.y), bfhi(kv.y)};
#pragma unroll
      for (int d = 0; d < 2; ++d) { float eb[4];
#pragma unroll
          for (int e = 0; e < 4; ++e) eb[e] = BC[(d * 64 + t) * 32 + dk4 + e];
          v2u qo, ko; qo.x = pk2(q4[0] * 0.17677669529663687f * __expf(eb[0]), q4[1] * 0.17677669529663687f * __expf(eb[1])); qo.y = pk2(q4[2] * 0.17677669529663687f * __expf(eb[2]), q4[3] * 0.17677669529663687f * __expf(eb[3]));
          ko.x = pk2(k4[0] * __expf(-eb[0]), k4[1] * __expf(-eb[1])); ko.y = pk2(k4[2] * __expf(-eb[2]), k4[3] * __expf(-eb[3]));
          *(LAS v2u*)(QT + d * 4096 + t32_off(t, dk4)) = qo; *(LAS v2u*)(KT + d * 4096 + t32_off(t, dk4)) = ko; }
      const int dk = C.tid >> 4, e4 = (C.tid & 15) * 4;
#pragma unroll
      for (int d = 0; d < 2; ++d) { const f32x4 sv = scv[d];
          *(LAS bf16*)(SCT + d * 4096 + t32_off(e4, dk)) = (bf16)f2bf(sv.x); *(LAS bf16*)(SCT + d * 4096 + t32_off(e4 + 1, dk)) = (bf16)f2bf(sv.y);
          *(LAS bf16*)(SCT + d * 4096 + t32_off(e4 + 2, dk)) = (bf16)f2bf(sv.z); *(LAS bf16*)(SCT + d * 4096 + t32_off(e4 + 3, dk)) = (bf16)f2bf(sv.w); } }
    __syncthreads();
    { int lane = C.lane; asm volatile("" : "+v"(lane)); const int q = lane >> 4, c = lane & 15, w = C.wave, d = w >> 2, mt = w & 3;
      const bf16x8 a = frag32(QT + d * 4096, mt * 16, lane);
#pragma unroll
      for (int nt = 0; nt < 4; ++nt) { f32x4 acc = {0.f, 0.f, 0.f, 0.f}; acc = MFMA16(a, frag32(KT + d * 4096, nt * 16, lane), acc);
#pragma unroll
          for (int r = 0; r < 4; ++r) { const int t = mt * 16 + 4 * q + r, s_ = nt * 16 + c; const bool keep = d ? (s_ >= t) : (s_ <= t);
              *(LAS bf16*)(AM + d * 8192 + t64_off(t, s_)) = (bf16)f2bf(keep ? acc[r] : 0.f); } } }
    __syncthreads();
    { int lane = C.lane; asm volatile("" : "+v"(lane)); const int q = lane >> 4, c = lane & 15, w = C.wave, d = w >> 2, ntk = w & 3;
      float* og = C.wsf(WS_OGLA) + ((size_t)d * M + ci.row0 + ntk * 16 + c) * 256 + h * 64 + 4 * q;
      const bf16x8 bq = frag32(QT + d * 4096, ntk * 16, lane), b0 = frag64(AM + d * 8192, ntk * 16, 0, lane), b1 = frag64(AM + d * 8192, ntk * 16, 32, lane);
#pragma unroll
      for (int me = 0; me < 4; ++me) { f32x4 acc = {0.f, 0.f, 0.f, 0.f};
          acc = MFMA16(frag64(C.lds + GL_VT, me * 16, 0, lane), b0, acc); acc = MFMA16(frag64(C.lds + GL_VT, me * 16, 32, lane), b1, acc);
          acc = MFMA16(frag32(SCT + d * 4096, me * 16, lane), bq, acc);
          *(f32x4*)(og + me * 16) = acc; } }
    __syncthreads();
}
__device__ __forceinline__ int t256_off(int row, int col) { return row * 512 + (((col >> 3) ^ (row & 15)) << 4) + (col & 7) * 2; }
__device__ __forceinline__ void s5_out_blk(Ctx& C, int l, int bi) {
    const int gd = bi & 31, g = gd >> 1, d = gd & 1, cg = bi >> 5, p = C.lane, q = p >> 4, c = p & 15;
    LAS unsigned char* BB = C.lds + S5_BB; LAS unsigned char* CB = C.lds + S5_CB;
    LAS float* BUT = (LAS float*)(C.lds + S5_BUT + C.wave * 8448); LAS unsigned char* HT = C.lds + S5_HT + C.wave * 4096;
    const bf16* PROJ = C.wsb(WS_PROJ); const float* S5HS = C.wsf(WS_S5HS); float* YS5 = C.wsf(WS_YS5);
    const int gi = (l * 2 + d) * 16 + g;
    { const float* cre = C.inp(I_CRE) + (size_t)gi * 1024; const float* cim = C.inp(I_CIM) + (size_t)gi * 1024;
#pragma unroll
      for (int k = 0; k < 4; ++k) { const int idx = C.tid + k * NTHR, ch = idx >> 7, kk = idx & 127;
          *(LAS bf16*)(CB + t128_off(ch, kk)) = (bf16)f2bf(kk < 64 ? cre[ch * 64 + kk] : -cim[ch * 64 + kk - 64]); } }
    S5Par P; s5_setup(C, l, d, g, p, P);
    if (C.wave == 0) s5_write_bb(P, BB, p);
    __syncthreads();
    const float lbr = (float)P.lbr, lbi = (float)P.lbi;
    bf16x8 ufr[2][4]; float hs[2][2];
#pragma unroll
    for (int j = 0; j < 2; ++j) { const size_t item = (size_t)((cg * 16 + C.wave * 2 + j) * 16 + g) * 2 + d; hs[j][0] = S5HS[item * 128 + p]; hs[j][1] = S5HS[item * 128 + 64 + p];
#pragma unroll
        for (int qq = 0; qq < 4; ++qq) ufr[j][qq] = s5_load_uf(PROJ, cg * 16 + C.wave * 2 + j, g, d ? 48 - 16 * qq : 16 * qq, p); }
#pragma unroll
    for (int j = 0; j < 2; ++j) { const int gc = cg * 16 + C.wave * 2 + j;
        float hr = hs[j][0], hi = hs[j][1];
#pragma unroll
        for (int qq = 0; qq < 4; ++qq) { const int tb = d ? 48 - 16 * qq : 16 * qq;
            s5_bu_quarter(ufr[j][qq], BB, BUT, p);
#pragma unroll
            for (int ii = 0; ii < 16; ++ii) { const int tl = d ? 15 - ii : ii; const float br = BUT[tl * 132 + p], bi2 = BUT[tl * 132 + 64 + p];
                const float nr = lbr * hr - lbi * hi + br, ni = lbr * hi + lbi * hr + bi2; hr = nr; hi = ni;
                *(LAS bf16*)(HT + t128_off(tl, p)) = (bf16)f2bf(hr); *(LAS bf16*)(HT + t128_off(tl, 64 + p)) = (bf16)f2bf(hi); }
            asm volatile("s_waitcnt lgkmcnt(0)" ::: "memory");
            f32x4 acc = {0.f, 0.f, 0.f, 0.f};
#pragma unroll
            for (int ks = 0; ks < 4; ++ks) acc = MFMA16(frag128(HT, 0, ks * 32, p), frag128(CB, 0, ks * 32, p), acc);
#pragma unroll
            for (int r = 0; r < 4; ++r) YS5[((size_t)d * M + gc * 64 + tb + 4 * q + r) * 256 + g * 16 + c] = acc[r];
            asm volatile("s_waitcnt lgkmcnt(0)" ::: "memory"); } }
    __syncthreads();
}

__device__ __forceinline__ void sub_barrier(Ctx& C, unsigned* cnt, unsigned target) {
    asm volatile("s_waitcnt vmcnt(0)" ::: "memory");
    __syncthreads();
    if (C.tid == 0) {
        __builtin_amdgcn_fence(__ATOMIC_RELEASE, "agent"); asm volatile("s_waitcnt vmcnt(0)" ::: "memory");
        __hip_atomic_fetch_add(cnt, 1u, __ATOMIC_RELAXED, __HIP_MEMORY_SCOPE_AGENT);
        unsigned spins = 0;
        while (__hip_atomic_load(cnt, __ATOMIC_RELAXED, __HIP_MEMORY_SCOPE_AGENT) < target) { __builtin_amdgcn_s_sleep(4); if (++spins > (1u << 22)) break; }
        __builtin_amdgcn_fence(__ATOMIC_ACQUIRE, "agent"); asm volatile("s_waitcnt vmcnt(0)" ::: "memory");
    }
    __syncthreads();
}
__device__ __forceinline__ int wq_next(Ctx& C, unsigned* q) {
    volatile LAS int* slot = (volatile LAS int*)(C.lds + LDS_CTL_OFF + 64);
    __syncthreads();
    if (C.tid == 0) *slot = (int)__hip_atomic_fetch_add(q, 1u, __ATOMIC_RELAXED, __HIP_MEMORY_SCOPE_AGENT);
    __syncthreads();
    return *slot;
}
__device__ __forceinline__ void ph_scan(Ctx& C, int l, int mode) {
    if (C.nb < 64) return;
    const int NS = C.nb - 16;
    if (C.vb < 16) { gdn_scan_unit(C, l, 16 + (C.vb >> 3), (C.vb >> 1) & 3, C.vb & 1, false); return; }
    unsigned* ctl = (unsigned*)(C.ws + WS_SUBBAR) + l * 256;
#define WQ_CTX() Ctx Ci = C; { int t_ = C.tid; asm volatile("" : "+v"(t_)); Ci.tid = t_; Ci.lane = t_ & 63; }
#pragma unroll 1
    for (int it = wq_next(C, ctl + 64); it < 472; it = wq_next(C, ctl + 64)) { WQ_CTX();
        if (it < 256) gdn_prep_item(Ci, l, it >> 2, it & 3);
        else if (it < 400) { const int u = it - 256; gla_scan_unit(Ci, l, u >> 3, (u >> 1) & 3, u & 1); }
        else s5_scan_unit(Ci, l, (it - 400) * NWAVES + Ci.wave); }
    sub_barrier(C, ctl, (unsigned)NS);
#pragma unroll 1
    for (int it = wq_next(C, ctl + 128); it < 896; it = wq_next(C, ctl + 128)) { WQ_CTX();
        if (it < 128) { const int u = 16 + it; gdn_scan_unit(Ci, l, (u - 16) >> 3, (u >> 1) & 3, u & 1, false); }
        else if (it < 384) s5_out_blk(Ci, l, it - 128);
        else { const int g = it - 384; gla_out_item(Ci, l, g >> 2, g & 3); } }
#undef WQ_CTX
}

__device__ __forceinline__ void ph_post(Ctx& C, int l) {
    LAS unsigned char* Gb = C.lds;
    const int tid = C.tid, lane = C.lane, wave = C.wave;
    const bf16* PROJ = C.wsb(WS_PROJ); const float* YS5 = C.wsf(WS_YS5); const bf16* WGT = C.wsb(WS_WGLU); bf16* HNp = C.wsb(WS_HN); const bf16* OGD = C.wsb(WS_OGDN);
    const float* glanw = C.inp(I_GLANW); const float* gdnnw = C.inp(I_GDNNW); const float* s5d = C.inp(I_S5D); const float* wglu = C.inp(I_WGLU); const float* bglu = C.inp(I_BGLU);
    for (int tile = C.vb; tile < 256; tile += C.nb) {
        const int r0 = tile * 32;
        for (int pr = wave; pr < 128; pr += NWAVES) { const int row = r0 + (pr >> 2), h = pr & 3;
            const float o = C.wsf(WS_OGLA)[(size_t)row * 256 + h * 64 + lane] + C.wsf(WS_OGLA)[((size_t)M + row) * 256 + h * 64 + lane];
            const float rs = __builtin_amdgcn_rsqf(wave_sum(o * o) * (1.f / 64.f) + 1e-6f);
            const float gate = bf2f(C.wsb(WS_PROJ)[(size_t)row * NINP + C_GOG + h * 64 + lane]);
            C.wsb(WS_HN)[(size_t)row * D + h * 64 + lane] = (bf16)f2bf(o * rs * glanw[l * 64 + lane] * siluf(gate)); }
        for (int pr = wave; pr < 128; pr += NWAVES) { const int row = r0 + (pr >> 2), h = pr & 3;
            const unsigned a0 = *(const unsigned*)(OGD + (size_t)row * 512 + h * 128 + 2 * lane), a1 = *(const unsigned*)(OGD + ((size_t)M + row) * 512 + h * 128 + 2 * lane);
            const float o0 = bflo(a0) + bflo(a1), o1 = bfhi(a0) + bfhi(a1);
            const float rs = __builtin_amdgcn_rsqf(wave_sum(o0 * o0 + o1 * o1) * (1.f / 128.f) + 1e-6f);
            const unsigned gg = *(const unsigned*)(PROJ + (size_t)row * NINP + C_DOG + h * 128 + 2 * lane);
            *(unsigned*)(HNp + (size_t)row * D + 256 + h * 128 + 2 * lane) = pk2(o0 * rs * gdnnw[l * 128 + 2 * lane] * siluf(bflo(gg)), o1 * rs * gdnnw[l * 128 + 2 * lane + 1] * siluf(bfhi(gg))); }
        for (int idx = tid; idx < 32 * 256; idx += NTHR) { const int tk = idx >> 8, row = r0 + tk, cix = idx & 255;
            const float y = bf2f(PROJ[(size_t)row * NINP + C_SU + cix]) * s5d[l * 256 + cix] + YS5[(size_t)row * 256 + cix] + YS5[((size_t)M + row) * 256 + cix];
            const float in = 0.7978845608028654f * (y + 0.044715f * y * y * y);
            *(LAS bf16*)(Gb + t256_off(tk, cix)) = (bf16)f2bf(0.5f * y * (2.0f - 2.0f * __builtin_amdgcn_rcpf(1.0f + __expf(2.0f * in)))); }
        __syncthreads();
        { const int q = lane >> 4, c = lane & 15;
          f32x4 acc[2][2];
#pragma unroll
          for (int a = 0; a < 2; ++a)
#pragma unroll
              for (int m = 0; m < 2; ++m) acc[a][m] = (f32x4){0.f, 0.f, 0.f, 0.f};
          const bf16* wt = WGT + (size_t)(wave * 32 + c) * 256 + 8 * q;
#pragma unroll
          for (int ks = 0; ks < 8; ++ks) { const bf16x8 a0 = *(const bf16x8*)(wt + ks * 32), a1 = *(const bf16x8*)(wt + 16 * 256 + ks * 32);
              const bf16x8 b0 = *(const LAS bf16x8*)(Gb + c * 512 + (((4 * ks + q) ^ c) << 4)), b1 = *(const LAS bf16x8*)(Gb + (16 + c) * 512 + (((4 * ks + q) ^ c) << 4));
              acc[0][0] = MFMA16(a0, b0, acc[0][0]); acc[0][1] = MFMA16(a0, b1, acc[0][1]); acc[1][0] = MFMA16(a1, b0, acc[1][0]); acc[1][1] = MFMA16(a1, b1, acc[1][1]); }
#pragma unroll
          for (int a = 0; a < 2; ++a)
#pragma unroll
              for (int m = 0; m < 2; ++m) { const int n0 = wave * 32 + a * 16 + 4 * q, tk = m * 16 + c;
                  const v2u gv = *(const LAS v2u*)(Gb + t256_off(tk, n0)); const f32x4 bg = *(const f32x4*)(bglu + l * 256 + n0);
                  v2u o; o.x = pk2(bflo(gv.x) * sigmf(acc[a][m][0] + bg.x), bfhi(gv.x) * sigmf(acc[a][m][1] + bg.y)); o.y = pk2(bflo(gv.y) * sigmf(acc[a][m][2] + bg.z), bfhi(gv.y) * sigmf(acc[a][m][3] + bg.w));
                  *(v2u*)(HNp + (size_t)(r0 + tk) * D + 768 + n0) = o; } }
        __syncthreads();
    }
}
constexpr int REP_KIND = -1, REP_N = 1;
#ifndef PHASE_MASK
#define PHASE_MASK 0xffffffffu
#endif
constexpr int PH_PER_LAYER = 11, N_PHASES = 1 + 2 * PH_PER_LAYER + 1;
#define MKCTX() Ctx C; { int tid_ = threadIdx.x; asm volatile("" : "+v"(tid_)); int vbr_ = blockIdx.x; asm volatile("" : "+s"(vbr_)); \
    C.lds = (LAS unsigned char*)lds_raw; C.tid = tid_; C.lane = tid_ & 63; C.wave = __builtin_amdgcn_readfirstlane(tid_ >> 6); \
    C.nb = gridDim.x; C.vb_raw = vbr_; C.vb = (C.nb % 8 == 0) ? (vbr_ % 8) * (C.nb / 8) + vbr_ / 8 : vbr_; \
    C.out = (float*)(GAS float*)C.ptab(34); C.ws = (unsigned char*)(GAS unsigned char*)C.ptab(35); }
#define IN(k) (lo <= (k) && (k) < hi)
#define SEAM(k) do { if ((k) + 1 < hi) xcd_barrier(bar); } while (0)
__device__ __forceinline__ float* ss_ptr(Ctx& C, int l, int inst) { return (float*)(C.ws + WS_SS) + (size_t)(l * 3 + inst) * M; }
template <int KIND>
__device__ __forceinline__ void gemm_res(Ctx& C, int l) {
    constexpr int j = KIND == 13; constexpr int KF = KIND == 10 ? D : FF; const bool first = (l == 0 && KIND == 3);
    const float* xb0 = C.outp(); const float* xb1 = xb0 + (size_t)MCTX * D;
    pg8::Gemm g{KIND == 10 ? C.wsb(WS_HN) : C.wsb(WS_H), KIND == 10 ? C.wsb(WS_WOUT) : C.wsb(WS_WD) + (size_t)j * D * FF, M, D, KF, KF}; pg8::StaticOrder S; S.init(M, D, C.nb, C.vb_raw, 1, 128);
    constexpr int gi = KIND == 3 ? 2 : (KIND == 10 ? 5 : 8);
    const int nl = KIND == 13 ? l + 1 : l, ninst = KIND == 3 ? 1 : (KIND == 10 ? 2 : 0); const bool has_next = nl < 2;
    pg8::EpiRes<true> E{first ? C.inp(I_XP) : xb0, first ? C.inp(I_XS) : xb1, C.outp(), KIND == 10 ? C.wsb(WS_HN2) : C.wsb(WS_HN), has_next ? ss_ptr(C, nl, ninst) : nullptr,
                  has_next ? C.wsf(WS_CW) + (size_t)(nl * 3 + ninst) * 3 * D : nullptr, C.wsf(WS_MOD) + (size_t)l * 3 * 9216 + gi * D, KIND == 10 ? 1.0f : 0.5f};
    pg8::gemm_phase<pg8::EpiRes<true>, pg8::StaticOrder, true, true, true>(C.lds, g, S, E, C.tid);
}
template <class Sched>
__device__ __forceinline__ const LAS float* fill_epi_lds(Ctx& C, const Sched& S, const float* SS, const float* bias, int ncols) {
    LAS float* EP = (LAS float*)(C.lds + 131072);
    for (int i = 0; i < 8; ++i) { pg8::Unit u; if (!S.next(i, u)) break;
        const int cid = u.pm < 16 ? 0 : 1 + ((u.pm - 16) >> 3), t = C.tid;
        EP[i * 512 + t] = t < 256 ? 1.0f / sqrtf(SS[u.pm * 256 + t] * (1.f / D) + 1e-6f) : bias[(size_t)cid * ncols + u.pn * 256 + (t - 256)]; }
    __syncthreads();
    return EP;
}
__device__ __forceinline__ void gemm_gu(Ctx& C, int l, int j) {
    pg8::Gemm g{j ? C.wsb(WS_HN2) : C.wsb(WS_HN), C.wsb(WS_WGU) + (size_t)j * NGU * D, M, NGU, D, D}; pg8::StaticOrder S; S.init(M, NGU, C.nb, C.vb_raw);
    pg8::EpiGU E{C.wsb(WS_H), fill_epi_lds(C, S, ss_ptr(C, l, j ? 2 : 0), C.wsf(WS_BGU) + (size_t)j * 3 * NGU, NGU)};
    pg8::gemm_phase<pg8::EpiGU, pg8::StaticOrder, true, true>(C.lds, g, S, E, C.tid);
}
__device__ __forceinline__ void gemm_inproj(Ctx& C, int l) {
    pg8::Gemm g{C.wsb(WS_HN), C.wsb(WS_WIN), M, NINP, D, D}; pg8::StaticOrder S; S.init(M, NINP, C.nb, C.vb_raw);
    pg8::EpiProj E{C.wsb(WS_PROJ), NINP, fill_epi_lds(C, S, ss_ptr(C, l, 1), C.wsf(WS_BIN), NINP)};
    pg8::gemm_phase<pg8::EpiProj, pg8::StaticOrder, true, true>(C.lds, g, S, E, C.tid);
}
__global__ void __launch_bounds__(NTHR, 2) fwd_kernel(Args a) {
    extern __shared__ __attribute__((aligned(16))) unsigned char lds_raw[];
    volatile LAS unsigned* MISC = (volatile LAS unsigned*)((LAS unsigned char*)lds_raw + LDS_CTL_OFF);
    if (threadIdx.x < 64) MISC[threadIdx.x] = 0u;
    if (threadIdx.x < 36) { const unsigned long long v = threadIdx.x < 34 ? (unsigned long long)a.in[threadIdx.x] : (threadIdx.x == 34 ? (unsigned long long)a.out : (unsigned long long)a.ws);
        MISC[64 + 2 * threadIdx.x] = (unsigned)v; MISC[64 + 2 * threadIdx.x + 1] = (unsigned)(v >> 32); }
    __syncthreads();
    XcdBarrier bar = xcd_barrier_post((unsigned*)(a.ws + WS_CTL) + CW_BAR, MISC + 8);
    const int lo = a.ph_lo, hi = a.ph_hi;
#define PHASE(k, kind, body) if (((PHASE_MASK >> ((kind) & 31)) & 1u) && IN(k)) { const int nrep_ = ((kind) == REP_KIND) ? REP_N : 1; _Pragma("unroll 1") for (int rep = 0; rep < nrep_; ++rep) { MKCTX(); body; } SEAM(k); }
    PHASE(0, 20, ph_mod(C); __syncthreads(); ph_wconv(C, 0))
#define LAYER(l) { constexpr int b = 1 + (l) * PH_PER_LAYER; \
        if ((l) > 0) { PHASE(b + 0, 0, ph_wconv(C, l)) } \
        PHASE(b + 1, 1, ph_bias(C, l); if ((l) == 0) ph_xb0(C)) \
        PHASE(b + 2, 2, gemm_gu(C, l, 0)) \
        PHASE(b + 3, 3, gemm_res<3>(C, l)) \
        PHASE(b + 4, 5, gemm_inproj(C, l)) \
        PHASE(b + 5, 6, ph_prep(C, l)) \
        PHASE(b + 6, 7, ph_scan(C, l, 0)) \
        PHASE(b + 7, 9, ph_post(C, l)) \
        PHASE(b + 8, 10, gemm_res<10>(C, l)) \
        PHASE(b + 9, 2, gemm_gu(C, l, 1)) \
        PHASE(b + 10, 3, gemm_res<13>(C, l)) }
    LAYER(0)
    LAYER(1)
    if (IN(N_PHASES - 1)) { MKCTX(); ph_final(C); if (REP_KIND == 100) for (int rep = 0; rep < REP_N; ++rep) xcd_barrier(bar); }
}

extern "C" void kernel_launch(void* const* d_in, const int* in_sizes, int n_in, void* d_out, int out_size, void* d_ws, size_t ws_size, hipStream_t stream) {
    static int grid = 0;
    if (grid == 0) {
        if (n_in != 34 || (size_t)out_size != O_END || ws_size < WS_END) { fprintf(stderr, "kernel_launch: unexpected shapes: n_in %d out %d ws %zu\n", n_in, out_size, ws_size); grid = -1; return; }
        int dev = 0, cus = 0, per_cu = 0;
        if (hipGetDevice(&dev) != hipSuccess || hipDeviceGetAttribute(&cus, hipDeviceAttributeMultiprocessorCount, dev) != hipSuccess) { grid = -1; return; }
        if (hipFuncSetAttribute((const void*)fwd_kernel, hipFuncAttributeMaxDynamicSharedMemorySize, LDS_BYTES) != hipSuccess) { fprintf(stderr, "kernel_launch: hipFuncSetAttribute failed\n"); grid = -1; return; }
        if (hipOccupancyMaxActiveBlocksPerMultiprocessor(&per_cu, (const void*)fwd_kernel, NTHR, LDS_BYTES) != hipSuccess || per_cu < 1) fprintf(stderr, "kernel_launch: occupancy query says %d\n", per_cu);
        (void)hipGetLastError();
        grid = cus;
    }
    if (grid < 0) return;
    (void)hipMemsetAsync((char*)d_ws + WS_CTL, 0, CTL_ZERO_BYTES, stream);
    Args a{};
    for (int i = 0; i < 34; ++i) a.in[i] = (const float*)d_in[i];
    a.out = (float*)d_out; a.ws = (unsigned char*)d_ws;
#ifndef ONE_LAUNCH
#define ONE_LAUNCH 1
#endif
#ifndef PROBE_PREFIX
#define PROBE_PREFIX 0
#endif
    if (PROBE_PREFIX > 0) { a.ph_lo = 0; a.ph_hi = PROBE_PREFIX; hipLaunchKernelGGL(fwd_kernel, dim3(grid), dim3(NTHR), LDS_BYTES, stream, a); (void)hipMemsetAsync((char*)d_ws + WS_CTL, 0, CTL_ZERO_BYTES, stream); }
    if (ONE_LAUNCH) { a.ph_lo = 0; a.ph_hi = N_PHASES; hipLaunchKernelGGL(fwd_kernel, dim3(grid), dim3(NTHR), LDS_BYTES, stream, a); }
    else for (int ph = 0; ph < N_PHASES; ++ph) { a.ph_lo = ph; a.ph_hi = ph + 1; hipLaunchKernelGGL(fwd_kernel, dim3(grid), dim3(NTHR), LDS_BYTES, stream, a); }
}
```

Measured before the change: 1.471 ms.

## Overlap weight conversion with GEMM tails and keep the residual stream in bf16

```diff
diff --git a/kernel.hip b/kernel.hip
--- a/kernel.hip
+++ b/kernel.hip
@@ -270,8 +270,8 @@
 constexpr size_t WS_SUBBAR = 48 * 1024;
 constexpr size_t WS_SS = 64 * 1024;
 constexpr size_t WS_CW = WS_MOD + 256 * 1024;
-constexpr size_t WS_BGU = WS_MOD + 512 * 1024;
-constexpr size_t WS_BIN = WS_BGU + 2 * 3 * 5632 * 4;
+constexpr size_t WS_BGU = 512 * 1024;
+constexpr size_t WS_BIN = WS_BGU + 2 * 2 * 3 * 5632 * 4;
 constexpr int LDS_BYTES = 152 * 1024;
 constexpr int LDS_CTL_OFF = 150 * 1024;
 
@@ -283,6 +283,7 @@
 #endif
 __device__ __forceinline__ unsigned f2bf(float f) { unsigned u = __builtin_bit_cast(unsigned, f); return (u + 0x7fffu + ((u >> 16) & 1u)) >> 16; }
 __device__ __forceinline__ unsigned pk2(float lo, float hi) { return f2bf(lo) | (f2bf(hi) << 16); }
+__device__ __forceinline__ unsigned pk2v(float lo, float hi) { unsigned r; asm volatile("v_cvt_pk_bf16_f32 %0, %1, %2" : "=v"(r) : "v"(lo), "v"(hi)); return r; }
 __device__ __forceinline__ float bf2f(unsigned short h) { return __builtin_bit_cast(float, (unsigned)h << 16); }
 __device__ __forceinline__ float bflo(unsigned u) { return __builtin_bit_cast(float, u << 16); }
 __device__ __forceinline__ float bfhi(unsigned u) { return __builtin_bit_cast(float, u & 0xffff0000u); }
@@ -335,7 +336,7 @@
         const int l = unit / 144, cb = (unit % 144) * 64, col = cb + C.lane;
         const float* w = wada + (size_t)l * 1024 * 9216 + col;
         float a0 = 0.f, a1 = 0.f, a2 = 0.f; const int k0 = C.wave * 128;
-#pragma unroll 8
+#pragma unroll 32
         for (int k = k0; k < k0 + 128; ++k) { const float wv = w[(size_t)k * 9216]; a0 += scond[k] * wv; a1 += scond[1024 + k] * wv; a2 += scond[2048 + k] * wv; }
         red[(C.wave * 3 + 0) * 64 + C.lane] = a0; red[(C.wave * 3 + 1) * 64 + C.lane] = a1; red[(C.wave * 3 + 2) * 64 + C.lane] = a2;
         __syncthreads();
@@ -348,48 +349,99 @@
     }
 }
 
-template <int MODE>
-__device__ __forceinline__ void transpose_item(const float* W, int K, int N, int NPAD, bf16* WT, LAS float* scr, int item, int lane) {
-    const int nblk = NPAD / 32, kb = item / nblk, nbk = item % nblk, k0 = 64 * kb, n0 = 32 * nbk;
-#pragma unroll 8
-    for (int i = 0; i < 32; ++i) { const int kk = 2 * i + (lane >> 5), n = n0 + (lane & 31); scr[kk * 33 + (lane & 31)] = (n < N) ? W[(size_t)(k0 + kk) * N + n] : 0.f; }
+constexpr int I_G = 16 * 88, I_D = 44 * 32, I_IN = 16 * 104, I_O = 16 * 32, I_GL = 4 * 8;
+constexpr int W_A = 0, W_B = 2 * I_G, W_DA = 4 * I_G, W_DB = W_DA + I_D, W_IN = W_DB + I_D, W_OUT = W_IN + I_IN, W_GLU = W_OUT + I_O, W_END = W_GLU + I_GL;
+constexpr int WC_SHL = 73728;
+__device__ __forceinline__ float* bgu_ptr(Ctx& C, int l, int j) { return (float*)(C.ws + WS_BGU) + (size_t)(l * 2 + j) * 3 * NGU; }
+__device__ __forceinline__ float* bin_ptr(Ctx& C, int l) { return (float*)(C.ws + WS_BIN) + (size_t)l * 3 * NINP; }
+#define WDECODE(it_) \
+    const float* W; bf16* WT; float* bias = nullptr; int K, N, NPAD, mode = 0, inst = 0, nrows = 0, r = (it_); \
+    if (r < 4 * I_G) { const int j = r / (2 * I_G), gu = (r / I_G) & 1; r %= I_G; W = C.inp(gu ? I_WU : I_WG) + (size_t)(l * 2 + j) * D * FF; WT = C.wsb(WS_WGU) + (size_t)j * NGU * D; K = D; N = FF; NPAD = FF; mode = 1 + gu; \
+        bias = bgu_ptr(C, l, j); inst = j ? 2 : 0; nrows = NGU; } \
+    else if (r < W_IN) { r -= 4 * I_G; const int j = r / I_D; r %= I_D; W = C.inp(I_WDN) + (size_t)(l * 2 + j) * FF * D; WT = C.wsb(WS_WD) + (size_t)j * D * FF; K = FF; N = D; NPAD = D; } \
+    else if (r < W_OUT) { r -= W_IN; W = C.inp(I_WIN) + (size_t)l * D * NIN; WT = C.wsb(WS_WIN); K = D; N = NIN; NPAD = NINP; bias = bin_ptr(C, l); inst = 1; nrows = NINP; } \
+    else if (r < W_GLU) { r -= W_OUT; W = C.inp(I_WOUT) + (size_t)l * D * D; WT = C.wsb(WS_WOUT); K = D; N = D; NPAD = D; } \
+    else { r -= W_GLU; W = C.inp(I_WGLU) + (size_t)l * 65536; WT = C.wsb(WS_WGLU); K = 256; N = 256; NPAD = 256; } \
+    const int nblk_ = NPAD / 32, k0 = 64 * (r / nblk_), n0 = 32 * (r % nblk_);
+__device__ __forceinline__ void wconv_load(Ctx& C, int l, int it, f32x4 (&v)[8]) {
+    WDECODE(it) (void)WT; (void)bias; (void)K; (void)mode; (void)inst; (void)nrows;
+    const int r8 = C.lane >> 3, c4 = (C.lane & 7) * 4;
+#pragma unroll
+    for (int i = 0; i < 8; ++i) { const f32x4 z = {0.f, 0.f, 0.f, 0.f}; v[i] = (n0 + c4 < N) ? *(const f32x4*)(W + (size_t)(k0 + 8 * i + r8) * N + n0 + c4) : z; }
+}
+template <bool WB>
+__device__ __forceinline__ void wconv_finish(Ctx& C, int l, int it, const f32x4 (&v)[8], LAS float* scr) {
+    WDECODE(it) (void)W; (void)N;
+    const int lane = C.lane;
+    { const int r8 = lane >> 3, c4 = (lane & 7) * 4;
+#pragma unroll
+      for (int i = 0; i < 8; ++i) { LAS float* d = scr + (8 * i + r8) * 33 + c4; d[0] = v[i].x; d[1] = v[i].y; d[2] = v[i].z; d[3] = v[i].w; } }
     asm volatile("s_waitcnt lgkmcnt(0)" ::: "memory");
     const int c = lane & 7;
+    float p[3][4];
 #pragma unroll
     for (int j = 0; j < 4; ++j) { const int nn = (lane >> 3) + 8 * j; const LAS float* s = scr + (8 * c) * 33 + nn;
-        v4u o; o.x = pk2(s[0 * 33], s[1 * 33]); o.y = pk2(s[2 * 33], s[3 * 33]); o.z = pk2(s[4 * 33], s[5 * 33]); o.w = pk2(s[6 * 33], s[7 * 33]);
-        const int n = n0 + nn; const int row = MODE == 0 ? n : (MODE == 1 ? 8 * (n >> 2) + (n & 3) : 8 * (n >> 2) + 4 + (n & 3));
-        *(v4u*)(WT + (size_t)row * K + k0 + 8 * c) = o; }
+        float sv[8];
+#pragma unroll
+        for (int t = 0; t < 8; ++t) sv[t] = s[t * 33];
+        v4u o; o.x = pk2(sv[0], sv[1]); o.y = pk2(sv[2], sv[3]); o.z = pk2(sv[4], sv[5]); o.w = pk2(sv[6], sv[7]);
+        const int n = n0 + nn; const int row = mode == 0 ? n : ((n >> 7) << 8) + (n & 127) + (mode == 2 ? 128 : 0);
+        *(v4u*)(WT + (size_t)row * K + k0 + 8 * c) = o;
+        if (WB) {
+#pragma unroll
+            for (int cid = 0; cid < 3; ++cid) { const LAS float* sh = (const LAS float*)(C.lds + WC_SHL) + (inst * 3 + cid) * 1024 + k0 + 8 * c; const f32x4 h0 = *(const LAS f32x4*)sh, h1 = *(const LAS f32x4*)(sh + 4);
+                p[cid][j] = (sv[0] * h0.x + sv[1] * h0.y) + (sv[2] * h0.z + sv[3] * h0.w) + (sv[4] * h1.x + sv[5] * h1.y) + (sv[6] * h1.z + sv[7] * h1.w); } } }
+    if (WB && bias != nullptr) {
+#pragma unroll
+        for (int cid = 0; cid < 3; ++cid)
+#pragma unroll
+            for (int j = 0; j < 4; ++j) { float x = p[cid][j]; x += __shfl_xor(x, 1); x += __shfl_xor(x, 2); x += __shfl_xor(x, 4); p[cid][j] = x; }
+        if (c < 4) { const int n = n0 + (lane >> 3) + 8 * c; const int row = mode == 0 ? n : ((n >> 7) << 8) + (n & 127) + (mode == 2 ? 128 : 0);
+#pragma unroll
+            for (int cid = 0; cid < 3; ++cid) { const float q = c == 0 ? p[cid][0] : (c == 1 ? p[cid][1] : (c == 2 ? p[cid][2] : p[cid][3])); atomicAdd(bias + (size_t)cid * nrows + row, q); } } }
     asm volatile("s_waitcnt lgkmcnt(0)" ::: "memory");
 }
-__device__ __forceinline__ void ph_wconv(Ctx& C, int l) {
+template <bool WB, int LO0, int HI0, int LO1 = 0, int HI1 = 0, int LO2 = 0, int HI2 = 0, int LO3 = 0, int HI3 = 0>
+__device__ __forceinline__ void wconv_set(Ctx& C, int l, int rk, int nblk) {
     LAS float* scr = (LAS float*)(C.lds + C.wave * 8448);
-    const int gw = C.vb * NWAVES + C.wave, NGW = C.nb * NWAVES;
-    constexpr int I_G = 16 * 88, I_D = 44 * 32, I_IN = 16 * 104, I_O = 16 * 32, I_GL = 4 * 8;
-    constexpr int NITEMS = 4 * I_G + 2 * I_D + I_IN + I_O + I_GL;
-    for (int it = gw; it < NITEMS; it += NGW) {
-        int r = it;
-        if (r < 4 * I_G) { const int j = r / (2 * I_G), gu = (r / I_G) & 1; r %= I_G;
-            const float* W = C.inp(gu ? I_WU : I_WG) + (size_t)(l * 2 + j) * D * FF; bf16* WT = C.wsb(WS_WGU) + (size_t)j * NGU * D;
-            if (gu) transpose_item<2>(W, D, FF, FF, WT, scr, r, C.lane); else transpose_item<1>(W, D, FF, FF, WT, scr, r, C.lane); continue; }
-        r -= 4 * I_G;
-        if (r < 2 * I_D) { const int j = r / I_D; r %= I_D; transpose_item<0>(C.inp(I_WDN) + (size_t)(l * 2 + j) * FF * D, FF, D, D, C.wsb(WS_WD) + (size_t)j * D * FF, scr, r, C.lane); continue; }
-        r -= 2 * I_D;
-        if (r < I_IN) { transpose_item<0>(C.inp(I_WIN) + (size_t)l * D * NIN, D, NIN, NINP, C.wsb(WS_WIN), scr, r, C.lane); continue; }
-        r -= I_IN;
-        if (r < I_O) { transpose_item<0>(C.inp(I_WOUT) + (size_t)l * D * D, D, D, D, C.wsb(WS_WOUT), scr, r, C.lane); continue; }
-        r -= I_O;
-        transpose_item<0>(C.inp(I_WGLU) + (size_t)l * 65536, 256, 256, 256, C.wsb(WS_WGLU), scr, r, C.lane);
-    }
-}
-
-__device__ __forceinline__ void ph_bias(Ctx& C, int l) {
+    constexpr int N0 = HI0 - LO0, N1 = HI1 - LO1, N2 = HI2 - LO2, N3 = HI3 - LO3, NT = N0 + N1 + N2 + N3;
+#define WSEL(v_) ((v_) < N0 ? LO0 + (v_) : ((v_) < N0 + N1 ? LO1 + ((v_) - N0) : ((v_) < N0 + N1 + N2 ? LO2 + ((v_) - N0 - N1) : LO3 + ((v_) - N0 - N1 - N2))))
+    int v = rk * NWAVES + C.wave; const int stride = nblk * NWAVES;
+    if (v >= NT) return;
+    f32x4 a[8]; wconv_load(C, l, WSEL(v), a);
+#pragma unroll 1
+    for (;;) { const int vn = v + stride; const bool more = vn < NT;
+        f32x4 bnx[8];
+#pragma unroll
+        for (int i = 0; i < 8; ++i) bnx[i] = a[i];
+        if (more) wconv_load(C, l, WSEL(vn), bnx);
+        wconv_finish<WB>(C, l, WSEL(v), a, scr);
+        if (!more) break;
+#pragma unroll
+        for (int i = 0; i < 8; ++i) a[i] = bnx[i];
+        v = vn; }
+#undef WSEL
+}
+__device__ __forceinline__ void wconv_stage_shift(Ctx& C, int l) {
+    const float* MOD = C.wsf(WS_MOD); LAS float* shl = (LAS float*)(C.lds + WC_SHL);
+    for (int i = C.tid; i < 9 * 1024; i += NTHR) { const int ic = i >> 10, inst = ic / 3, cid = ic % 3, k = i & 1023; shl[i] = MOD[(l * 3 + cid) * 9216 + (inst * 3) * D + k]; }
+    __syncthreads();
+}
+template <bool WB, int LO0, int HI0, int LO1 = 0, int HI1 = 0, int LO2 = 0, int HI2 = 0, int LO3 = 0, int HI3 = 0>
+__device__ __forceinline__ void tail_fill(Ctx& C, int l, int nunits) {
+    const int rem = nunits % C.nb; if (rem == 0 || C.vb_raw < rem) return;
+    asm volatile("s_waitcnt vmcnt(0) lgkmcnt(0)" ::: "memory"); __syncthreads();
+    if (WB) wconv_stage_shift(C, l);
+    wconv_set<WB, LO0, HI0, LO1, HI1, LO2, HI2, LO3, HI3>(C, l, C.vb_raw - rem, C.nb - rem);
+}
+
+__device__ __forceinline__ void ph_bias(Ctx& C, int l, int part) {
     const int gw = C.vb * NWAVES + C.wave, NGW = C.nb * NWAVES, lane = C.lane;
     const float* MOD = C.wsf(WS_MOD);
-    for (int part = 0; part < 3; ++part) {
+    {
         const int inst = part == 0 ? 0 : (part == 1 ? 2 : 1), nrows = part < 2 ? NGU : NINP;
         const bf16* W = part < 2 ? C.wsb(WS_WGU) + (size_t)part * NGU * D : C.wsb(WS_WIN);
-        float* out = part < 2 ? C.wsf(WS_BGU) + (size_t)part * 3 * NGU : C.wsf(WS_BIN);
+        float* out = part < 2 ? bgu_ptr(C, l, part) : bin_ptr(C, l);
         float sh[3][16];
 #pragma unroll
         for (int cid = 0; cid < 3; ++cid)
@@ -416,19 +468,31 @@
         ss = wave_sum(ss); if (C.lane == 0) SS[m] = ss;
     }
 }
-__device__ __forceinline__ void ph_final(Ctx& C) {
+struct FinalRows { v4u r[4][2]; float rstd[4]; f32x4 w[2][2]; };
+__device__ __forceinline__ void ph_final_load(Ctx& C, FinalRows& F) {
     const int gw = C.vb * NWAVES + C.wave, NGW = C.nb * NWAVES;
-    const float* nw = C.inp(I_FNW);
-    for (int m = gw; m < M; m += NGW) {
-        float* xr = C.outp() + (size_t)m * D;
-        f32x4 v[4]; float ss = 0.f;
-#pragma unroll
-        for (int j = 0; j < 4; ++j) { v[j] = *(const f32x4*)(xr + C.lane * 4 + 256 * j); ss += (v[j].x * v[j].x + v[j].y * v[j].y) + (v[j].z * v[j].z + v[j].w * v[j].w); }
-        const float rstd = 1.0f / sqrtf(wave_sum(ss) * (1.f / D) + 1e-6f);
-#pragma unroll
-        for (int j = 0; j < 4; ++j) { const int c0 = C.lane * 4 + 256 * j; const f32x4 w4 = *(const f32x4*)(nw + c0);
-            f32x4 o; o.x = v[j].x * rstd * w4.x; o.y = v[j].y * rstd * w4.y; o.z = v[j].z * rstd * w4.z; o.w = v[j].w * rstd * w4.w; *(f32x4*)(xr + c0) = o; }
-    }
+    const bf16* X = C.wsb(WS_HN); const float* nw = C.inp(I_FNW);
+#pragma unroll
+    for (int j = 0; j < 2; ++j) { F.w[j][0] = *(const f32x4*)(nw + j * 512 + C.lane * 8); F.w[j][1] = *(const f32x4*)(nw + j * 512 + C.lane * 8 + 4); }
+#pragma unroll
+    for (int k = 0; k < 4; ++k) { const int m = gw + k * NGW; const int mc = m < M ? m : M - 1;
+        F.r[k][0] = *(const v4u*)(X + (size_t)mc * D + C.lane * 8); F.r[k][1] = *(const v4u*)(X + (size_t)mc * D + 512 + C.lane * 8); }
+#pragma unroll
+    for (int k = 0; k < 4; ++k) { float ss = 0.f;
+#pragma unroll
+        for (int j = 0; j < 2; ++j) { const v4u x = F.r[k][j]; ss += (bflo(x.x) * bflo(x.x) + bfhi(x.x) * bfhi(x.x)) + (bflo(x.y) * bflo(x.y) + bfhi(x.y) * bfhi(x.y)) + (bflo(x.z) * bflo(x.z) + bfhi(x.z) * bfhi(x.z)) + (bflo(x.w) * bflo(x.w) + bfhi(x.w) * bfhi(x.w)); }
+        F.rstd[k] = 1.0f / sqrtf(wave_sum(ss) * (1.f / D) + 1e-6f); }
+}
+__device__ __forceinline__ void ph_final_store(Ctx& C, const FinalRows& F) {
+    const int gw = C.vb * NWAVES + C.wave, NGW = C.nb * NWAVES;
+#pragma unroll
+    for (int k = 0; k < 4; ++k) { const int m = gw + k * NGW; if (m >= M) continue;
+        float* xr = C.outp() + (size_t)m * D; const float rs = F.rstd[k];
+#pragma unroll
+        for (int j = 0; j < 2; ++j) { const v4u x = F.r[k][j]; const int c0 = j * 512 + C.lane * 8; const f32x4 w0 = F.w[j][0], w1 = F.w[j][1];
+            f32x4 o0, o1; o0.x = bflo(x.x) * rs * w0.x; o0.y = bfhi(x.x) * rs * w0.y; o0.z = bflo(x.y) * rs * w0.z; o0.w = bfhi(x.y) * rs * w0.w;
+            o1.x = bflo(x.z) * rs * w1.x; o1.y = bfhi(x.z) * rs * w1.y; o1.z = bflo(x.w) * rs * w1.z; o1.w = bfhi(x.w) * rs * w1.w;
+            *(f32x4*)(xr + c0) = o0; *(f32x4*)(xr + c0 + 4) = o1; } }
 }
 
 namespace pg8 {
@@ -436,44 +500,54 @@
     static constexpr bool PERM = true, AFTER_DRAIN = false;
     bf16_t* Hout; const PG8_LAS float* ep;
     __device__ __forceinline__ void operator()(const f32x4 (&acc)[2][2][4][2], const Unit& u, int wr, int wc, int fr, int fq) const {
-        const int row0 = u.pm * BM + wr * 64 + fr, hcol0 = u.pn * 128 + wc * 16 + 4 * fq;
+        const int hcol0 = u.pn * 128 + wc * 32 + 8 * fq;
         const PG8_LAS float* e = ep + u.idx * 512;
         f32x4 bg[2], bu[2];
 #pragma unroll
-        for (int bj = 0; bj < 2; ++bj) { bg[bj] = *(const PG8_LAS f32x4*)(e + 256 + wc * 32 + 8 * fq + bj * HALF); bu[bj] = *(const PG8_LAS f32x4*)(e + 256 + wc * 32 + 8 * fq + bj * HALF + 4); }
+        for (int n = 0; n < 2; ++n) { bg[n] = *(const PG8_LAS f32x4*)(e + 256 + wc * 32 + 8 * fq + 4 * n); bu[n] = *(const PG8_LAS f32x4*)(e + 256 + HALF + wc * 32 + 8 * fq + 4 * n); }
 #pragma unroll
         for (int ai = 0; ai < 2; ++ai)
 #pragma unroll
             for (int m = 0; m < 4; ++m) { const int rl = wr * 64 + fr + ai * HALF + m * 16; const float rs = e[rl]; bf16_t* rowp = Hout + (size_t)(u.pm * BM + rl) * FF + hcol0;
-#pragma unroll
-                for (int bj = 0; bj < 2; ++bj) { const f32x4 g = acc[ai][bj][m][0] * rs + bg[bj], uu = acc[ai][bj][m][1] * rs + bu[bj];
-                    v2u w; w.x = cvt_pk_bf16(siluf(g[0]) * uu[0], siluf(g[1]) * uu[1]); w.y = cvt_pk_bf16(siluf(g[2]) * uu[2], siluf(g[3]) * uu[3]);
-                    *(v2u*)(rowp + bj * 64) = w; } }
+                const f32x4 g0 = acc[ai][0][m][0] * rs + bg[0], g1 = acc[ai][0][m][1] * rs + bg[1], u0 = acc[ai][1][m][0] * rs + bu[0], u1 = acc[ai][1][m][1] * rs + bu[1];
+                u32x4 w; w.x = cvt_pk_bf16(siluf(g0[0]) * u0[0], siluf(g0[1]) * u0[1]); w.y = cvt_pk_bf16(siluf(g0[2]) * u0[2], siluf(g0[3]) * u0[3]);
+                w.z = cvt_pk_bf16(siluf(g1[0]) * u1[0], siluf(g1[1]) * u1[1]); w.w = cvt_pk_bf16(siluf(g1[2]) * u1[2], siluf(g1[3]) * u1[3]);
+                *(u32x4*)rowp = w; }
     }
 };
 template <bool NB1> struct EpiRes {
-    static constexpr bool PERM = false, AFTER_DRAIN = false;
-    const float* base0; const float* base1; float* X; bf16_t* XB; float* SS; const float* cw; const float* gate; float scale;
-    __device__ __forceinline__ void operator()(const f32x4 (&acc)[2][2][4][2], const Unit& u, int wr, int wc, int fr, int fq) const {
-        const int row0 = u.pm * BM + wr * 64 + fr, col0 = u.pn * (NB1 ? HALF : BM) + wc * 32 + 4 * fq; constexpr int NBJ = NB1 ? 1 : 2;
+    static constexpr bool PERM = true, AFTER_DRAIN = false;
+    const float* base0; const float* base1; bf16_t* X; bf16_t* Xo; bf16_t* XB; float* SS;        const float* cw; const float* gate; float scale; bool first;
+    __device__ __forceinline__ void operator()(const f32x4 (&acc)[2][2][4][2], const Unit& u, int wr, int wc, int fr, int fq) const { if (first) run<true>(acc, u, wr, wc, fr, fq); else run<false>(acc, u, wr, wc, fr, fq); }
+    template <bool FIRST>
+    __device__ __forceinline__ void run(const f32x4 (&acc)[2][2][4][2], const Unit& u, int wr, int wc, int fr, int fq) const {
+        static_assert(NB1, "256 x 128 units only");
+        const int row0 = u.pm * BM + wr * 64 + fr, col0 = u.pn * HALF + wc * 32 + 8 * fq;
         const int cid = u.pm < 16 ? 0 : 1 + ((u.pm - 16) >> 3);
-        f32x4 gv[2][2], cv[2][2];
-#pragma unroll
-        for (int bj = 0; bj < NBJ; ++bj)
-#pragma unroll
-            for (int n = 0; n < 2; ++n) { gv[bj][n] = *(const f32x4*)(gate + cid * 9216 + col0 + bj * HALF + n * 16) * scale; cv[bj][n] = cw ? *(const f32x4*)(cw + cid * D + col0 + bj * HALF + n * 16) : (f32x4){0.f, 0.f, 0.f, 0.f}; }
-#pragma unroll
-        for (int ai = 0; ai < 2; ++ai)
-#pragma unroll
-            for (int m = 0; m < 4; ++m) { const int row = row0 + ai * HALF + m * 16;
-                const float* bp = (row < MCTX ? base0 + (size_t)row * D : base1 + (size_t)(row - MCTX) * D) + col0; float* xp = X + (size_t)row * D + col0; float ss = 0.f;
-#pragma unroll
-                for (int bj = 0; bj < NBJ; ++bj)
-#pragma unroll
-                    for (int n = 0; n < 2; ++n) { const f32x4 xn = *(const f32x4*)(bp + bj * HALF + n * 16) + gv[bj][n] * acc[ai][bj][m][n]; *(f32x4*)(xp + bj * HALF + n * 16) = xn;
-                        if (cw) { ss += (xn[0] * xn[0] + xn[1] * xn[1]) + (xn[2] * xn[2] + xn[3] * xn[3]); const f32x4 y = xn * cv[bj][n];
-                            v2u o; o.x = cvt_pk_bf16(y[0], y[1]); o.y = cvt_pk_bf16(y[2], y[3]); *(v2u*)(XB + (size_t)row * D + col0 + bj * HALF + n * 16) = o; } }
-                if (cw) { ss += __shfl_xor(ss, 16); ss += __shfl_xor(ss, 32); if (fq == 0) atomicAdd(SS + row, ss); } }
+        f32x4 gv[2], cv[2];
+#pragma unroll
+        for (int n = 0; n < 2; ++n) { gv[n] = *(const f32x4*)(gate + cid * 9216 + col0 + n * 4) * scale; cv[n] = cw ? *(const f32x4*)(cw + cid * D + col0 + n * 4) : (f32x4){0.f, 0.f, 0.f, 0.f}; }
+        f32x4 b0[8], b1[8];
+#pragma unroll
+        for (int k = 0; k < 8; ++k) { const int row = row0 + (k >> 2) * HALF + (k & 3) * 16;
+            if (FIRST) { const float* bp = (row < MCTX ? base0 + (size_t)row * D : base1 + (size_t)(row - MCTX) * D) + col0; b0[k] = *(const f32x4*)bp; b1[k] = *(const f32x4*)(bp + 4); }
+            else { const u32x4 bx = *(const u32x4*)(X + (size_t)row * D + col0); b0[k] = (f32x4){bflo(bx.x), bfhi(bx.x), bflo(bx.y), bfhi(bx.y)}; b1[k] = (f32x4){bflo(bx.z), bfhi(bx.z), bflo(bx.w), bfhi(bx.w)}; } }
+        float ss[8];
+#pragma unroll
+        for (int k = 0; k < 8; ++k) { const int ai = k >> 2, m = k & 3, row = row0 + ai * HALF + m * 16;
+            const f32x4 x0 = b0[k] + gv[0] * acc[ai][0][m][0], x1 = b1[k] + gv[1] * acc[ai][0][m][1];
+            { u32x4 xo; xo.x = cvt_pk_bf16(x0[0], x0[1]); xo.y = cvt_pk_bf16(x0[2], x0[3]); xo.z = cvt_pk_bf16(x1[0], x1[1]); xo.w = cvt_pk_bf16(x1[2], x1[3]); *(u32x4*)(Xo + (size_t)row * D + col0) = xo; }
+            ss[k] = ((x0[0] * x0[0] + x0[1] * x0[1]) + (x0[2] * x0[2] + x0[3] * x0[3])) + ((x1[0] * x1[0] + x1[1] * x1[1]) + (x1[2] * x1[2] + x1[3] * x1[3]));
+            if (cw) { const f32x4 y0 = x0 * cv[0], y1 = x1 * cv[1];
+                u32x4 o; o.x = cvt_pk_bf16(y0[0], y0[1]); o.y = cvt_pk_bf16(y0[2], y0[3]); o.z = cvt_pk_bf16(y1[0], y1[1]); o.w = cvt_pk_bf16(y1[2], y1[3]); *(u32x4*)(XB + (size_t)row * D + col0) = o; } }
+        if (cw) {
+#pragma unroll
+            for (int k = 0; k < 8; ++k) ss[k] += __shfl_xor(ss[k], 16);
+#pragma unroll
+            for (int k = 0; k < 8; ++k) ss[k] += __shfl_xor(ss[k], 32);
+            if (fq == 0) {
+#pragma unroll
+                for (int k = 0; k < 8; ++k) atomicAdd(SS + row0 + (k >> 2) * HALF + (k & 3) * 16, ss[k]); } }
     }
 };
 struct EpiProj {
@@ -610,12 +684,17 @@
         for (int ks = 0; ks < 4; ++ks) { const bf16x8 a = frag128(L + (isq ? QB : KB), mt * 16, ks * 32, lane);
 #pragma unroll
             for (int nt = 0; nt < 4; ++nt) acc[nt] = MFMA16(a, frag128(L + KB, nt * 16, ks * 32, lane), acc[nt]); }
+        float g0t[4], g1t[4], b0t[4], b1t[4], g0s[4], g1s[4];
+#pragma unroll
+        for (int r = 0; r < 4; ++r) { const int t = mt * 16 + 4 * q + r; g0t[r] = SG[t]; g1t[r] = SG[64 + t]; b0t[r] = SG[128 + t]; b1t[r] = SG[192 + t]; }
+#pragma unroll
+        for (int nt = 0; nt < 4; ++nt) { g0s[nt] = SG[nt * 16 + c]; g1s[nt] = SG[64 + nt * 16 + c]; }
 #pragma unroll
         for (int nt = 0; nt < 4; ++nt)
 #pragma unroll
             for (int r = 0; r < 4; ++r) { const int t = mt * 16 + 4 * q + r, s = nt * 16 + c; const float v = acc[nt][r];
-                const float e0 = (s <= t) ? __expf(SG[t] - SG[s]) : 0.f, e1 = (s >= t) ? __expf(SG[64 + t] - SG[64 + s]) : 0.f;
-                if (!isq) { ((LAS float*)(L + L0))[t * 64 + s] = (s < t) ? SG[128 + t] * e0 * v : 0.f; ((LAS float*)(L + L1))[(63 - t) * 64 + (63 - s)] = (s > t) ? SG[192 + t] * e1 * v : 0.f; }
+                const float e0 = __expf(fminf(g0t[r] - g0s[nt], 0.f)) * (s <= t ? 1.f : 0.f), e1 = __expf(fminf(g1t[r] - g1s[nt], 0.f)) * (s >= t ? 1.f : 0.f);
+                if (!isq) { ((LAS float*)(L + L0))[t * 64 + s] = (s < t ? b0t[r] : 0.f) * e0 * v; ((LAS float*)(L + L1))[(63 - t) * 64 + (63 - s)] = (s > t ? b1t[r] : 0.f) * e1 * v; }
                 else { *(LAS bf16*)(L + QKM0 + t64_off(t, s)) = (bf16)f2bf(e0 * v); *(LAS bf16*)(L + QKM0 + 8192 + t64_off(t, s)) = (bf16)f2bf(e1 * v); } }
     }
     __syncthreads();
@@ -722,7 +801,7 @@
         _Pragma("unroll") for (int nt = 0; nt < 4; ++nt) gl8(Q.ol[nt], op_ + (size_t)nt * 16 * 512); gl4(Q.egl, GEGL + pid_); }
 #define SC_STEP(n, Q) { const int gc_s = SC_GC(n); const LAS unsigned char* B = L + ((n) % 3) * 49152; \
         bf16x8 sb[4]; \
-        _Pragma("unroll") for (int ks = 0; ks < 4; ++ks) { v4u p_; p_.x = pk2(acc[2 * ks][0], acc[2 * ks][1]); p_.y = pk2(acc[2 * ks][2], acc[2 * ks][3]); p_.z = pk2(acc[2 * ks + 1][0], acc[2 * ks + 1][1]); p_.w = pk2(acc[2 * ks + 1][2], acc[2 * ks + 1][3]); sb[ks] = __builtin_bit_cast(bf16x8, p_); } \
+        _Pragma("unroll") for (int ks = 0; ks < 4; ++ks) { v4u p_; p_.x = pk2v(acc[2 * ks][0], acc[2 * ks][1]); p_.y = pk2v(acc[2 * ks][2], acc[2 * ks][3]); p_.z = pk2v(acc[2 * ks + 1][0], acc[2 * ks + 1][1]); p_.w = pk2v(acc[2 * ks + 1][2], acc[2 * ks + 1][3]);     sb[ks] = __builtin_bit_cast(bf16x8, p_); } \
         SC_WAIT_QO(Q, 33) \
         f32x4 oacc[4]; \
         _Pragma("unroll") for (int nt = 0; nt < 4; ++nt) { oacc[nt][0] = bflo(Q.ol[nt].x); oacc[nt][1] = bfhi(Q.ol[nt].x); oacc[nt][2] = bflo(Q.ol[nt].y); oacc[nt][3] = bfhi(Q.ol[nt].y); } \
@@ -773,20 +852,40 @@
     LAS float* BC = (LAS float*)(C.lds + GL_BC); LAS float* TOT = (LAS float*)(C.lds + GL_TOT);
     int lane = C.lane; asm volatile("" : "+v"(lane)); const int w = C.wave, t = lane;
     const bf16* pr = PROJ + (size_t)(ci.row0 + t) * NINP;
-#pragma unroll
-    for (int d = 0; d < 2; ++d) { float lr[16]; load16bf(pr + (d ? C_GLRB : C_GLRF), lr);
-        const float* up = C.inp(I_GKUP) + (size_t)(l * 2 + d) * 16 * 128 + h * 32 + w * 4; const float* bias = C.inp(I_GKB) + (l * 2 + d) * 128 + h * 32 + w * 4;
-#pragma unroll
-        for (int e = 0; e < 4; ++e) { float z = bias[e];
-#pragma unroll
-            for (int r = 0; r < 16; ++r) z += lr[r] * up[r * 128 + e];
-            const float lg = (fminf(z, 0.f) - __logf(1.0f + __expf(-fabsf(z)))) * (1.0f / 16.0f);
-            float ps = lg;
-#pragma unroll
-            for (int off = 1; off < 64; off <<= 1) { const float v = lane_read(ps, t >= off ? t - off : t); if (t >= off) ps += v; }
-            const float tot = lane_read(ps, 63);
-            BC[(d * 64 + t) * 32 + w * 4 + e] = d ? (tot - ps + lg) : ps;
-            if (t == 0) TOT[d * 32 + w * 4 + e] = tot; } }
+    float lg[2][4];
+#pragma unroll
+    for (int d = 0; d < 2; ++d) {
+        float lr[16]; load16bf(pr + (d ? C_GLRB : C_GLRF), lr);
+        const float* up = C.inp(I_GKUP) + (size_t)(l * 2 + d) * 16 * 128 + h * 32 + w * 4;
+        f32x4 upv[16];
+#pragma unroll
+        for (int r = 0; r < 16; ++r) upv[r] = *(const f32x4*)(up + r * 128);
+        f32x4 z = *(const f32x4*)(C.inp(I_GKB) + (l * 2 + d) * 128 + h * 32 + w * 4);
+#pragma unroll
+        for (int r = 0; r < 16; ++r) z = z + upv[r] * lr[r];
+#pragma unroll
+        for (int e = 0; e < 4; ++e) lg[d][e] = (fminf(z[e], 0.f) - __logf(1.0f + __expf(-fabsf(z[e])))) * (1.0f / 16.0f); }
+    float ps[2][4];
+#pragma unroll
+    for (int d = 0; d < 2; ++d)
+#pragma unroll
+        for (int e = 0; e < 4; ++e) ps[d][e] = lg[d][e];
+#pragma unroll
+    for (int off = 1; off < 64; off <<= 1) { const int src = t >= off ? t - off : t; float v[2][4];
+#pragma unroll
+        for (int d = 0; d < 2; ++d)
+#pragma unroll
+            for (int e = 0; e < 4; ++e) v[d][e] = lane_read(ps[d][e], src);
+#pragma unroll
+        for (int d = 0; d < 2; ++d)
+#pragma unroll
+            for (int e = 0; e < 4; ++e) if (t >= off) ps[d][e] += v[d][e]; }
+#pragma unroll
+    for (int d = 0; d < 2; ++d)
+#pragma unroll
+        for (int e = 0; e < 4; ++e) { const float tot = lane_read(ps[d][e], 63);
+            BC[(d * 64 + t) * 32 + w * 4 + e] = d ? (tot - ps[d][e] + lg[d][e]) : ps[d][e];
+            if (t == 0) TOT[d * 32 + w * 4 + e] = tot; }
 }
 __device__ __forceinline__ void gla_load_vt(Ctx& C, const ChunkInfo& ci, int h, const bf16* PROJ) {
     const int t = C.tid >> 3, e8 = (C.tid & 7) * 8; float v[8];
@@ -1024,14 +1123,27 @@
     __syncthreads();
 }
 
-__device__ __forceinline__ void sub_barrier(Ctx& C, unsigned* cnt, unsigned target) {
+__device__ __forceinline__ void sub_census(Ctx& C, unsigned* ctl) { if (C.tid == 0) (void)xb_add(ctl + 16 + xb_xcc_id(), 1u); }
+__device__ __forceinline__ void sub_barrier(Ctx& C, unsigned* ctl, unsigned target) {
     asm volatile("s_waitcnt vmcnt(0)" ::: "memory");
     __syncthreads();
     if (C.tid == 0) {
-        __builtin_amdgcn_fence(__ATOMIC_RELEASE, "agent"); asm volatile("s_waitcnt vmcnt(0)" ::: "memory");
-        __hip_atomic_fetch_add(cnt, 1u, __ATOMIC_RELAXED, __HIP_MEMORY_SCOPE_AGENT);
+        const unsigned x = xb_xcc_id();
+        unsigned sum, mine, nx, sp = 0u;
+        for (;;) {
+            sum = 0u; mine = 0u; nx = 0u;
+#pragma unroll
+            for (unsigned j = 0; j < 16; ++j) { const unsigned c = xb_ld(ctl + 16 + j); sum += c; nx += (c > 0u) ? 1u : 0u; mine = (j == x) ? c : mine; }
+            if (sum == target) break;
+            __builtin_amdgcn_s_sleep(1); if (++sp > (1u << 20)) break;
+        }
+        const unsigned old = xb_add(ctl + 32 + x, 1u);
+        if (old + 1u == mine) {
+            __builtin_amdgcn_fence(__ATOMIC_RELEASE, "agent"); asm volatile("s_waitcnt vmcnt(0)" ::: "memory");
+            (void)xb_add(ctl, 1u);
+        }
         unsigned spins = 0;
-        while (__hip_atomic_load(cnt, __ATOMIC_RELAXED, __HIP_MEMORY_SCOPE_AGENT) < target) { __builtin_amdgcn_s_sleep(4); if (++spins > (1u << 22)) break; }
+        while (xb_ld(ctl) < nx) { __builtin_amdgcn_s_sleep(2); if (++spins > (1u << 22)) break; }
         __builtin_amdgcn_fence(__ATOMIC_ACQUIRE, "agent"); asm volatile("s_waitcnt vmcnt(0)" ::: "memory");
     }
     __syncthreads();
@@ -1048,6 +1160,7 @@
     const int NS = C.nb - 16;
     if (C.vb < 16) { gdn_scan_unit(C, l, 16 + (C.vb >> 3), (C.vb >> 1) & 3, C.vb & 1, false); return; }
     unsigned* ctl = (unsigned*)(C.ws + WS_SUBBAR) + l * 256;
+    sub_census(C, ctl);
 #define WQ_CTX() Ctx Ci = C; { int t_ = C.tid; asm volatile("" : "+v"(t_)); Ci.tid = t_; Ci.lane = t_ & 63; }
 #pragma unroll 1
     for (int it = wq_next(C, ctl + 64); it < 472; it = wq_next(C, ctl + 64)) { WQ_CTX();
@@ -1066,21 +1179,44 @@
 __device__ __forceinline__ void ph_post(Ctx& C, int l) {
     LAS unsigned char* Gb = C.lds;
     const int tid = C.tid, lane = C.lane, wave = C.wave;
-    const bf16* PROJ = C.wsb(WS_PROJ); const float* YS5 = C.wsf(WS_YS5); const bf16* WGT = C.wsb(WS_WGLU); bf16* HNp = C.wsb(WS_HN); const bf16* OGD = C.wsb(WS_OGDN);
+    const bf16* PROJ = C.wsb(WS_PROJ); const float* YS5 = C.wsf(WS_YS5); const bf16* WGT = C.wsb(WS_WGLU); bf16* HNp = C.wsb(WS_HN); const bf16* OGD = C.wsb(WS_OGDN); const float* OGLAp = C.wsf(WS_OGLA);
     const float* glanw = C.inp(I_GLANW); const float* gdnnw = C.inp(I_GDNNW); const float* s5d = C.inp(I_S5D); const float* wglu = C.inp(I_WGLU); const float* bglu = C.inp(I_BGLU);
     for (int tile = C.vb; tile < 256; tile += C.nb) {
         const int r0 = tile * 32;
-        for (int pr = wave; pr < 128; pr += NWAVES) { const int row = r0 + (pr >> 2), h = pr & 3;
-            const float o = C.wsf(WS_OGLA)[(size_t)row * 256 + h * 64 + lane] + C.wsf(WS_OGLA)[((size_t)M + row) * 256 + h * 64 + lane];
-            const float rs = __builtin_amdgcn_rsqf(wave_sum(o * o) * (1.f / 64.f) + 1e-6f);
-            const float gate = bf2f(C.wsb(WS_PROJ)[(size_t)row * NINP + C_GOG + h * 64 + lane]);
-            C.wsb(WS_HN)[(size_t)row * D + h * 64 + lane] = (bf16)f2bf(o * rs * glanw[l * 64 + lane] * siluf(gate)); }
-        for (int pr = wave; pr < 128; pr += NWAVES) { const int row = r0 + (pr >> 2), h = pr & 3;
-            const unsigned a0 = *(const unsigned*)(OGD + (size_t)row * 512 + h * 128 + 2 * lane), a1 = *(const unsigned*)(OGD + ((size_t)M + row) * 512 + h * 128 + 2 * lane);
-            const float o0 = bflo(a0) + bflo(a1), o1 = bfhi(a0) + bfhi(a1);
-            const float rs = __builtin_amdgcn_rsqf(wave_sum(o0 * o0 + o1 * o1) * (1.f / 128.f) + 1e-6f);
-            const unsigned gg = *(const unsigned*)(PROJ + (size_t)row * NINP + C_DOG + h * 128 + 2 * lane);
-            *(unsigned*)(HNp + (size_t)row * D + 256 + h * 128 + 2 * lane) = pk2(o0 * rs * gdnnw[l * 128 + 2 * lane] * siluf(bflo(gg)), o1 * rs * gdnnw[l * 128 + 2 * lane + 1] * siluf(bfhi(gg))); }
+#pragma unroll
+        for (int kb = 0; kb < 16; kb += 8) {
+            float o[8], gt[8], ss[8];
+#pragma unroll
+            for (int k = 0; k < 8; ++k) { const int pr = wave + (kb + k) * NWAVES, row = r0 + (pr >> 2), h = pr & 3;
+                o[k] = OGLAp[(size_t)row * 256 + h * 64 + lane] + OGLAp[((size_t)M + row) * 256 + h * 64 + lane]; gt[k] = bf2f(PROJ[(size_t)row * NINP + C_GOG + h * 64 + lane]); ss[k] = o[k] * o[k]; }
+#pragma unroll
+            for (int off = 1; off < 64; off <<= 1) { float v[8];
+#pragma unroll
+                for (int k = 0; k < 8; ++k) v[k] = __shfl_xor(ss[k], off);
+#pragma unroll
+                for (int k = 0; k < 8; ++k) ss[k] += v[k]; }
+            const float nwv = glanw[l * 64 + lane];
+#pragma unroll
+            for (int k = 0; k < 8; ++k) { const int pr = wave + (kb + k) * NWAVES, row = r0 + (pr >> 2), h = pr & 3;
+                HNp[(size_t)row * D + h * 64 + lane] = (bf16)f2bf(o[k] * __builtin_amdgcn_rsqf(ss[k] * (1.f / 64.f) + 1e-6f) * nwv * siluf(gt[k])); } }
+#pragma unroll
+        for (int kb = 0; kb < 16; kb += 8) {
+            float o0[8], o1[8], ss[8]; unsigned gg[8];
+#pragma unroll
+            for (int k = 0; k < 8; ++k) { const int pr = wave + (kb + k) * NWAVES, row = r0 + (pr >> 2), h = pr & 3;
+                const unsigned a0 = *(const unsigned*)(OGD + (size_t)row * 512 + h * 128 + 2 * lane), a1 = *(const unsigned*)(OGD + ((size_t)M + row) * 512 + h * 128 + 2 * lane);
+                gg[k] = *(const unsigned*)(PROJ + (size_t)row * NINP + C_DOG + h * 128 + 2 * lane);
+                o0[k] = bflo(a0) + bflo(a1); o1[k] = bfhi(a0) + bfhi(a1); ss[k] = o0[k] * o0[k] + o1[k] * o1[k]; }
+#pragma unroll
+            for (int off = 1; off < 64; off <<= 1) { float v[8];
+#pragma unroll
+                for (int k = 0; k < 8; ++k) v[k] = __shfl_xor(ss[k], off);
+#pragma unroll
+                for (int k = 0; k < 8; ++k) ss[k] += v[k]; }
+            const float nw0 = gdnnw[l * 128 + 2 * lane], nw1 = gdnnw[l * 128 + 2 * lane + 1];
+#pragma unroll
+            for (int k = 0; k < 8; ++k) { const int pr = wave + (kb + k) * NWAVES, row = r0 + (pr >> 2), h = pr & 3; const float rs = __builtin_amdgcn_rsqf(ss[k] * (1.f / 128.f) + 1e-6f);
+                *(unsigned*)(HNp + (size_t)row * D + 256 + h * 128 + 2 * lane) = pk2(o0[k] * rs * nw0 * siluf(bflo(gg[k])), o1[k] * rs * nw1 * siluf(bfhi(gg[k]))); } }
         for (int idx = tid; idx < 32 * 256; idx += NTHR) { const int tk = idx >> 8, row = r0 + tk, cix = idx & 255;
             const float y = bf2f(PROJ[(size_t)row * NINP + C_SU + cix]) * s5d[l * 256 + cix] + YS5[(size_t)row * 256 + cix] + YS5[((size_t)M + row) * 256 + cix];
             const float in = 0.7978845608028654f * (y + 0.044715f * y * y * y);
@@ -1097,11 +1233,14 @@
           for (int ks = 0; ks < 8; ++ks) { const bf16x8 a0 = *(const bf16x8*)(wt + ks * 32), a1 = *(const bf16x8*)(wt + 16 * 256 + ks * 32);
               const bf16x8 b0 = *(const LAS bf16x8*)(Gb + c * 512 + (((4 * ks + q) ^ c) << 4)), b1 = *(const LAS bf16x8*)(Gb + (16 + c) * 512 + (((4 * ks + q) ^ c) << 4));
               acc[0][0] = MFMA16(a0, b0, acc[0][0]); acc[0][1] = MFMA16(a0, b1, acc[0][1]); acc[1][0] = MFMA16(a1, b0, acc[1][0]); acc[1][1] = MFMA16(a1, b1, acc[1][1]); }
+          f32x4 bgv[2];
+#pragma unroll
+          for (int a = 0; a < 2; ++a) bgv[a] = *(const f32x4*)(bglu + l * 256 + wave * 32 + a * 16 + 4 * q);
 #pragma unroll
           for (int a = 0; a < 2; ++a)
 #pragma unroll
               for (int m = 0; m < 2; ++m) { const int n0 = wave * 32 + a * 16 + 4 * q, tk = m * 16 + c;
-                  const v2u gv = *(const LAS v2u*)(Gb + t256_off(tk, n0)); const f32x4 bg = *(const f32x4*)(bglu + l * 256 + n0);
+                  const v2u gv = *(const LAS v2u*)(Gb + t256_off(tk, n0)); const f32x4 bg = bgv[a];
                   v2u o; o.x = pk2(bflo(gv.x) * sigmf(acc[a][m][0] + bg.x), bfhi(gv.x) * sigmf(acc[a][m][1] + bg.y)); o.y = pk2(bflo(gv.y) * sigmf(acc[a][m][2] + bg.z), bfhi(gv.y) * sigmf(acc[a][m][3] + bg.w));
                   *(v2u*)(HNp + (size_t)(r0 + tk) * D + 768 + n0) = o; } }
         __syncthreads();
@@ -1122,12 +1261,11 @@
 template <int KIND>
 __device__ __forceinline__ void gemm_res(Ctx& C, int l) {
     constexpr int j = KIND == 13; constexpr int KF = KIND == 10 ? D : FF; const bool first = (l == 0 && KIND == 3);
-    const float* xb0 = C.outp(); const float* xb1 = xb0 + (size_t)MCTX * D;
     pg8::Gemm g{KIND == 10 ? C.wsb(WS_HN) : C.wsb(WS_H), KIND == 10 ? C.wsb(WS_WOUT) : C.wsb(WS_WD) + (size_t)j * D * FF, M, D, KF, KF}; pg8::StaticOrder S; S.init(M, D, C.nb, C.vb_raw, 1, 128);
     constexpr int gi = KIND == 3 ? 2 : (KIND == 10 ? 5 : 8);
     const int nl = KIND == 13 ? l + 1 : l, ninst = KIND == 3 ? 1 : (KIND == 10 ? 2 : 0); const bool has_next = nl < 2;
-    pg8::EpiRes<true> E{first ? C.inp(I_XP) : xb0, first ? C.inp(I_XS) : xb1, C.outp(), KIND == 10 ? C.wsb(WS_HN2) : C.wsb(WS_HN), has_next ? ss_ptr(C, nl, ninst) : nullptr,
-                  has_next ? C.wsf(WS_CW) + (size_t)(nl * 3 + ninst) * 3 * D : nullptr, C.wsf(WS_MOD) + (size_t)l * 3 * 9216 + gi * D, KIND == 10 ? 1.0f : 0.5f};
+    pg8::EpiRes<true> E{C.inp(I_XP), C.inp(I_XS), (bf16*)C.outp(), has_next ? (bf16*)C.outp() : C.wsb(WS_HN)  , KIND == 10 ? C.wsb(WS_HN2) : C.wsb(WS_HN), has_next ? ss_ptr(C, nl, ninst) : nullptr,
+                  has_next ? C.wsf(WS_CW) + (size_t)(nl * 3 + ninst) * 3 * D : nullptr, C.wsf(WS_MOD) + (size_t)l * 3 * 9216 + gi * D, KIND == 10 ? 1.0f : 0.5f, first};
     pg8::gemm_phase<pg8::EpiRes<true>, pg8::StaticOrder, true, true, true>(C.lds, g, S, E, C.tid);
 }
 template <class Sched>
@@ -1141,12 +1279,12 @@
 }
 __device__ __forceinline__ void gemm_gu(Ctx& C, int l, int j) {
     pg8::Gemm g{j ? C.wsb(WS_HN2) : C.wsb(WS_HN), C.wsb(WS_WGU) + (size_t)j * NGU * D, M, NGU, D, D}; pg8::StaticOrder S; S.init(M, NGU, C.nb, C.vb_raw);
-    pg8::EpiGU E{C.wsb(WS_H), fill_epi_lds(C, S, ss_ptr(C, l, j ? 2 : 0), C.wsf(WS_BGU) + (size_t)j * 3 * NGU, NGU)};
+    pg8::EpiGU E{C.wsb(WS_H), fill_epi_lds(C, S, ss_ptr(C, l, j ? 2 : 0), bgu_ptr(C, l, j), NGU)};
     pg8::gemm_phase<pg8::EpiGU, pg8::StaticOrder, true, true>(C.lds, g, S, E, C.tid);
 }
 __device__ __forceinline__ void gemm_inproj(Ctx& C, int l) {
     pg8::Gemm g{C.wsb(WS_HN), C.wsb(WS_WIN), M, NINP, D, D}; pg8::StaticOrder S; S.init(M, NINP, C.nb, C.vb_raw);
-    pg8::EpiProj E{C.wsb(WS_PROJ), NINP, fill_epi_lds(C, S, ss_ptr(C, l, 1), C.wsf(WS_BIN), NINP)};
+    pg8::EpiProj E{C.wsb(WS_PROJ), NINP, fill_epi_lds(C, S, ss_ptr(C, l, 1), bin_ptr(C, l), NINP)};
     pg8::gemm_phase<pg8::EpiProj, pg8::StaticOrder, true, true>(C.lds, g, S, E, C.tid);
 }
 __global__ void __launch_bounds__(NTHR, 2) fwd_kernel(Args a) {
@@ -1158,23 +1296,22 @@
     __syncthreads();
     XcdBarrier bar = xcd_barrier_post((unsigned*)(a.ws + WS_CTL) + CW_BAR, MISC + 8);
     const int lo = a.ph_lo, hi = a.ph_hi;
-#define PHASE(k, kind, body) if (((PHASE_MASK >> ((kind) & 31)) & 1u) && IN(k)) { const int nrep_ = ((kind) == REP_KIND) ? REP_N : 1; _Pragma("unroll 1") for (int rep = 0; rep < nrep_; ++rep) { MKCTX(); body; } SEAM(k); }
-    PHASE(0, 20, ph_mod(C); __syncthreads(); ph_wconv(C, 0))
+#define PHASE(k, kind, ...) if (((PHASE_MASK >> ((kind) & 31)) & 1u) && IN(k)) { const int nrep_ = ((kind) == REP_KIND) ? REP_N : 1; _Pragma("unroll 1") for (int rep = 0; rep < nrep_; ++rep) { MKCTX(); __VA_ARGS__; } SEAM(k); }
+    PHASE(0, 20, ph_mod(C); __syncthreads(); if (C.vb >= 32) wconv_set<false, W_A, W_B, W_GLU, W_END>(C, 0, C.vb - 32, C.nb - 32))
 #define LAYER(l) { constexpr int b = 1 + (l) * PH_PER_LAYER; \
-        if ((l) > 0) { PHASE(b + 0, 0, ph_wconv(C, l)) } \
-        PHASE(b + 1, 1, ph_bias(C, l); if ((l) == 0) ph_xb0(C)) \
-        PHASE(b + 2, 2, gemm_gu(C, l, 0)) \
+        if ((l) == 0) { PHASE(b + 1, 1, ph_bias(C, l, 0); ph_xb0(C); wconv_stage_shift(C, l); wconv_set<true, W_B, W_DA>(C, l, C.vb, C.nb)) } \
+        PHASE(b + 2, 2, gemm_gu(C, l, 0); if ((l) == 0) tail_fill<true, W_DA, W_DB, W_IN, W_OUT>(C, l, 704); else tail_fill<true, W_IN, W_OUT>(C, l, 704)) \
         PHASE(b + 3, 3, gemm_res<3>(C, l)) \
-        PHASE(b + 4, 5, gemm_inproj(C, l)) \
+        PHASE(b + 4, 5, gemm_inproj(C, l); if ((l) == 0) { tail_fill<false, W_OUT, W_GLU>(C, l, 416); tail_fill<true, W_DA, W_DB, W_A, W_A + I_G>(C, (l) + 1, 416); } else tail_fill<true, W_B, W_DA, W_OUT, W_END>(C, l, 416)) \
         PHASE(b + 5, 6, ph_prep(C, l)) \
         PHASE(b + 6, 7, ph_scan(C, l, 0)) \
         PHASE(b + 7, 9, ph_post(C, l)) \
         PHASE(b + 8, 10, gemm_res<10>(C, l)) \
-        PHASE(b + 9, 2, gemm_gu(C, l, 1)) \
+        PHASE(b + 9, 2, gemm_gu(C, l, 1); if ((l) == 0) { tail_fill<false, W_DB, W_IN>(C, l, 704); tail_fill<true, W_A + I_G, W_B>(C, (l) + 1, 704); } else tail_fill<false, W_DB, W_IN>(C, l, 704)) \
         PHASE(b + 10, 3, gemm_res<13>(C, l)) }
     LAYER(0)
     LAYER(1)
-    if (IN(N_PHASES - 1)) { MKCTX(); ph_final(C); if (REP_KIND == 100) for (int rep = 0; rep < REP_N; ++rep) xcd_barrier(bar); }
+    if (IN(N_PHASES - 1)) { MKCTX(); FinalRows F; ph_final_load(C, F); ph_final_store(C, F); if (REP_KIND == 100) for (int rep = 0; rep < REP_N; ++rep) xcd_barrier(bar); }
 }
 
 extern "C" void kernel_launch(void* const* d_in, const int* in_sizes, int n_in, void* d_out, int out_size, void* d_ws, size_t ws_size, hipStream_t stream) {
```

Result: faster. 1.286 ms (-12.6%).
